# Optimization experiments

Measured on AMD Instinct MI355X. Metric: run time of the kernel, lower is better.

Reference implementation:

```python
"""Hybrid bidirectional encoder trunk: DEPTH layers of a Griffin-style gated parallel-branch token mixer.

Each layer runs, in order:
  1. a macaron half-step SwiGLU FFN;
  2. three parallel bidirectional token mixers on one RMSNorm-ed input:
     differential attention, multi-head latent attention, and windowed GQA with a sink logit;
  3. a 4-head cross-attention into the memory tokens;
  4. a second half-step SwiGLU FFN.
A final RMSNorm is applied after the last layer.

Inputs:
  x (BATCH, SEQ, D_MODEL) float32
  mem (BATCH, 256, D_MODEL) float32
  positions (BATCH, SEQ) int32
  per-layer weights stacked on a leading DEPTH axis.
Output: (BATCH, SEQ, D_MODEL).
"""
import math
import jax, jax.numpy as jnp
from jax import lax
import numpy as np

D_MODEL = 2048
BATCH = 1
SEQ = 8192
DEPTH = 4

BLOCK = 128
DIFF_HEADS = 8
DIFF_QK_DIM = 64
DIFF_V_DIM = 2 * DIFF_QK_DIM
MLA_HEADS = 8
MLA_Q_RANK = 512
MLA_KV_RANK = 512
MLA_NOPE = 128
MLA_ROPE = 64
MLA_V = 128
GQA_HEADS = 8
GQA_KV_HEADS = 2
GQA_GROUP = GQA_HEADS // GQA_KV_HEADS
GQA_DIM = 128
WINDOW = 128
N_BRANCH = 3
BRANCH_WIDTH = 1024
MEM_LEN = 256
XA_HEADS = 4
XA_DIM = 128
D_FF = 5632
ROPE_THETA = 10000.0
EPS = 1e-6
DIFF_SUBLN_EPS = 1e-5
NEG_INF = -1e30

DIFF_Q_COLS = DIFF_HEADS * 2 * DIFF_QK_DIM
DIFF_K_COLS = DIFF_HEADS * 2 * DIFF_QK_DIM
DIFF_V_COLS = DIFF_HEADS * DIFF_V_DIM
GQA_Q_COLS = GQA_HEADS * GQA_DIM
GQA_KV_COLS = GQA_KV_HEADS * GQA_DIM
IN_WIDTHS = (DIFF_Q_COLS, DIFF_K_COLS, DIFF_V_COLS, MLA_Q_RANK, MLA_KV_RANK, MLA_ROPE,
             GQA_Q_COLS, GQA_KV_COLS, GQA_KV_COLS)
D_IN = sum(IN_WIDTHS)
IN_SPLITS = tuple(int(v) for v in np.cumsum(IN_WIDTHS)[:-1])


def rms_norm(x, g, eps=EPS):
    xf = x.astype(jnp.float32)
    y = xf * lax.rsqrt(jnp.mean(xf * xf, axis=-1, keepdims=True) + eps)
    return (y * g.astype(jnp.float32)).astype(x.dtype)


def rope_tables(positions, dim):
    inv = ROPE_THETA ** (-jnp.arange(0, dim, 2, dtype=jnp.float32) / dim)
    ang = positions.astype(jnp.float32)[..., None] * inv
    return jnp.cos(ang), jnp.sin(ang)


def apply_rope(x, cos, sin):
    shape = cos.shape[:2] + (1,) * (x.ndim - 3) + cos.shape[-1:]
    c = cos.reshape(shape).astype(x.dtype)
    s = sin.reshape(shape).astype(x.dtype)
    x1, x2 = jnp.split(x, 2, axis=-1)
    return jnp.concatenate([x1 * c - x2 * s, x2 * c + x1 * s], axis=-1)


def to_query_blocks(t):
    b, s = t.shape[:2]
    t = t.reshape((b, s // BLOCK, BLOCK) + t.shape[2:])
    return jnp.moveaxis(t, 1, 0)


def from_query_blocks(t):
    t = jnp.moveaxis(t, 0, 1)
    return t.reshape((t.shape[0], t.shape[1] * t.shape[2]) + t.shape[3:])


def swiglu(x, w_gu, w_down):
    g, u = jnp.split(x @ w_gu, 2, axis=-1)
    return (jax.nn.silu(g) * u) @ w_down


def diff_attention(q, k, v, lam, sub_g, lambda_init):
    scale = DIFF_QK_DIM ** -0.5

    def block(qb):
        s = jnp.einsum('bqhcd,bkhcd->bhcqk', qb, k).astype(jnp.float32) * scale
        p = jax.nn.softmax(s, axis=-1)
        w = p[:, :, 0] - lam * p[:, :, 1]
        return jnp.einsum('bhqk,bkhd->bqhd', w.astype(v.dtype), v)

    o = from_query_blocks(lax.map(block, to_query_blocks(q)))
    o = rms_norm(o, sub_g, eps=DIFF_SUBLN_EPS) * (1.0 - lambda_init)
    return o.reshape(o.shape[:2] + (DIFF_HEADS * DIFF_V_DIM,))


def mla_attention(c_q, c_kv, k_rope, g_q, g_kv, w_uq, w_ukv, cos, sin):
    b, s = c_q.shape[:2]
    q = (rms_norm(c_q, g_q) @ w_uq).reshape(b, s, MLA_HEADS, MLA_NOPE + MLA_ROPE)
    q_nope = q[..., :MLA_NOPE]
    q_rope = apply_rope(q[..., MLA_NOPE:], cos, sin)
    kv = (rms_norm(c_kv, g_kv) @ w_ukv).reshape(b, s, MLA_HEADS, MLA_NOPE + MLA_V)
    k_nope = kv[..., :MLA_NOPE]
    v = kv[..., MLA_NOPE:]
    k_r = apply_rope(k_rope, cos, sin)
    scale = (MLA_NOPE + MLA_ROPE) ** -0.5

    def block(qs):
        qn, qr = qs
        sc = (jnp.einsum('bqhd,bkhd->bhqk', qn, k_nope).astype(jnp.float32)
              + jnp.einsum('bqhr,bkr->bhqk', qr, k_r).astype(jnp.float32)) * scale
        p = jax.nn.softmax(sc, axis=-1)
        return jnp.einsum('bhqk,bkhd->bqhd', p.astype(v.dtype), v)

    o = from_query_blocks(lax.map(block, (to_query_blocks(q_nope), to_query_blocks(q_rope))))
    return o.reshape(b, s, MLA_HEADS * MLA_V)


def window_gqa(q, k, v, sink):
    b, s = q.shape[:2]
    nb = s // BLOCK
    qb = q.reshape(b, nb, BLOCK, GQA_KV_HEADS, GQA_GROUP, GQA_DIM)

    def band(t):
        tb = t.reshape(b, nb, BLOCK, GQA_KV_HEADS, GQA_DIM)
        tp = jnp.pad(tb, ((0, 0), (1, 1), (0, 0), (0, 0), (0, 0)))
        return jnp.concatenate([tp[:, :-2], tp[:, 1:-1], tp[:, 2:]], axis=2)

    kb, vb = band(k), band(v)
    sc = jnp.einsum('bnqhgd,bnkhd->bnhgqk', qb, kb).astype(jnp.float32) * (GQA_DIM ** -0.5)
    r = jnp.arange(BLOCK)[:, None]
    c = jnp.arange(3 * BLOCK)[None, :]
    rel = c - BLOCK - r
    kpos = jnp.arange(nb)[:, None, None] * BLOCK - BLOCK + c
    valid = (jnp.abs(rel) <= WINDOW)[None] & (kpos >= 0) & (kpos < s)
    sc = jnp.where(valid[None, :, None, None], sc, NEG_INF)
    sink_col = jnp.broadcast_to(
        sink.astype(jnp.float32).reshape(1, 1, GQA_KV_HEADS, GQA_GROUP, 1, 1), sc.shape[:-1] + (1,))
    p = jax.nn.softmax(jnp.concatenate([sc, sink_col], axis=-1), axis=-1)[..., :-1]
    o = jnp.einsum('bnhgqk,bnkhd->bnqhgd', p.astype(v.dtype), vb)
    return o.reshape(b, s, GQA_HEADS * GQA_DIM)


def memory_cross_attention(hn, memn, wq, wkv, wo):
    b, s = hn.shape[:2]
    m = memn.shape[1]
    q = (hn @ wq).reshape(b, s, XA_HEADS, XA_DIM)
    kv = (memn @ wkv).reshape(b, m, 2, XA_HEADS, XA_DIM)
    sc = jnp.einsum('bqhd,bkhd->bhqk', q, kv[:, :, 0]).astype(jnp.float32) * (XA_DIM ** -0.5)
    p = jax.nn.softmax(sc, axis=-1)
    o = jnp.einsum('bhqk,bkhd->bqhd', p.astype(hn.dtype), kv[:, :, 1])
    return o.reshape(b, s, XA_HEADS * XA_DIM) @ wo


def setup_inputs(seed: int = 0) -> dict:
    key = jax.random.key(seed)
    ks = jax.random.split(key, 32)
    f32 = jnp.float32

    def w(k, shape, fan_in):
        return jax.random.normal(k, shape, f32) * (fan_in ** -0.5)

    def gain(k, shape):
        return 1.0 + 0.02 * jax.random.normal(k, shape, f32)

    L, D = DEPTH, D_MODEL
    return {
        'x': jax.random.normal(ks[0], (BATCH, SEQ, D), f32),
        'mem': jax.random.normal(ks[1], (BATCH, MEM_LEN, D), f32),
        'positions': jnp.broadcast_to(jnp.arange(SEQ, dtype=jnp.int32), (BATCH, SEQ)),
        'ffn1_norm': gain(ks[2], (L, D)),
        'ffn1_w_gu': w(ks[3], (L, D, 2 * D_FF), D),
        'ffn1_w_down': w(ks[4], (L, D_FF, D), D_FF),
        'mix_norm': gain(ks[5], (L, D)),
        'w_in': w(ks[6], (L, D, D_IN), D),
        'diff_lambda': 0.1 * jax.random.normal(ks[7], (L, 4, DIFF_QK_DIM), f32),
        'diff_subln': gain(ks[8], (L, DIFF_V_DIM)),
        'mla_q_norm': gain(ks[9], (L, MLA_Q_RANK)),
        'mla_kv_norm': gain(ks[10], (L, MLA_KV_RANK)),
        'mla_w_uq': w(ks[11], (L, MLA_Q_RANK, MLA_HEADS * (MLA_NOPE + MLA_ROPE)), MLA_Q_RANK),
        'mla_w_ukv': w(ks[12], (L, MLA_KV_RANK, MLA_HEADS * (MLA_NOPE + MLA_V)), MLA_KV_RANK),
        'gqa_sink': 0.5 * jax.random.normal(ks[13], (L, GQA_HEADS), f32),
        'w_branch': w(ks[14], (L, N_BRANCH, BRANCH_WIDTH, D), BRANCH_WIDTH),
        'w_gate': w(ks[15], (L, D, N_BRANCH * D), D),
        'b_gate': 0.02 * jax.random.normal(ks[16], (L, N_BRANCH * D), f32),
        'w_o': w(ks[17], (L, D, D), D),
        'xa_norm': gain(ks[18], (L, D)),
        'mem_norm': gain(ks[19], (L, D)),
        'xa_wq': w(ks[20], (L, D, XA_HEADS * XA_DIM), D),
        'xa_wkv': w(ks[21], (L, D, 2 * XA_HEADS * XA_DIM), D),
        'xa_wo': w(ks[22], (L, XA_HEADS * XA_DIM, D), XA_HEADS * XA_DIM),
        'ffn2_norm': gain(ks[23], (L, D)),
        'ffn2_w_gu': w(ks[24], (L, D, 2 * D_FF), D),
        'ffn2_w_down': w(ks[25], (L, D_FF, D), D_FF),
        'final_norm': gain(ks[26], (D,)),
    }


def reference(x, mem, positions, ffn1_norm, ffn1_w_gu, ffn1_w_down, mix_norm, w_in,
              diff_lambda, diff_subln, mla_q_norm, mla_kv_norm, mla_w_uq, mla_w_ukv,
              gqa_sink, w_branch, w_gate, b_gate, w_o, xa_norm, mem_norm, xa_wq, xa_wkv,
              xa_wo, ffn2_norm, ffn2_w_gu, ffn2_w_down, final_norm):
    b, s, d = x.shape
    cos64, sin64 = rope_tables(positions, DIFF_QK_DIM)
    cos128, sin128 = rope_tables(positions, GQA_DIM)
    h = x
    for l in range(DEPTH):
        lambda_init = 0.8 - 0.6 * math.exp(-0.3 * l)
        h = h + 0.5 * swiglu(rms_norm(h, ffn1_norm[l]), ffn1_w_gu[l], ffn1_w_down[l])

        u = rms_norm(h, mix_norm[l])
        dq, dk, dv, cq, ckv, kr, gq, gk, gv = jnp.split(u @ w_in[l], IN_SPLITS, axis=-1)

        dq = apply_rope(dq.reshape(b, s, DIFF_HEADS, 2, DIFF_QK_DIM), cos64, sin64)
        dk = apply_rope(dk.reshape(b, s, DIFF_HEADS, 2, DIFF_QK_DIM), cos64, sin64)
        dv = dv.reshape(b, s, DIFF_HEADS, DIFF_V_DIM)
        lp = diff_lambda[l].astype(jnp.float32)
        lam = jnp.exp(jnp.sum(lp[0] * lp[1])) - jnp.exp(jnp.sum(lp[2] * lp[3])) + lambda_init
        o_diff = diff_attention(dq, dk, dv, lam, diff_subln[l], lambda_init)

        o_mla = mla_attention(cq, ckv, kr, mla_q_norm[l], mla_kv_norm[l],
                              mla_w_uq[l], mla_w_ukv[l], cos64, sin64)

        gq = apply_rope(gq.reshape(b, s, GQA_HEADS, GQA_DIM), cos128, sin128)
        gk = apply_rope(gk.reshape(b, s, GQA_KV_HEADS, GQA_DIM), cos128, sin128)
        gv = gv.reshape(b, s, GQA_KV_HEADS, GQA_DIM)
        o_gqa = window_gqa(gq, gk, gv, gqa_sink[l])

        branches = jnp.stack([o_diff, o_mla, o_gqa], axis=2)
        gate = jax.nn.sigmoid((u @ w_gate[l] + b_gate[l]).astype(jnp.float32))
        gate = gate.astype(u.dtype).reshape(b, s, N_BRANCH, d)
        merged = jnp.sum(jnp.einsum('bsne,ned->bsnd', branches, w_branch[l]) * gate, axis=2)
        h = h + merged @ w_o[l]

        h = h + memory_cross_attention(rms_norm(h, xa_norm[l]), rms_norm(mem, mem_norm[l]),
                                       xa_wq[l], xa_wkv[l], xa_wo[l])

        h = h + 0.5 * swiglu(rms_norm(h, ffn2_norm[l]), ffn2_w_gu[l], ffn2_w_down[l])
    return rms_norm(h, final_norm)
```

## Files before the change

kernel.hip:

```cpp
#include <hip/hip_runtime.h>
#include <cstdio>
#include <cmath>
#include <cstdint>
#ifndef MK_PER_PHASE
#define MK_PER_PHASE 0
#endif
#ifndef MK_ONLY
#define MK_ONLY -1
#endif
#ifndef MK_DUP
#define MK_DUP -1
#endif
namespace pg8 {
#define PG8_LAS __attribute__((address_space(3)))
typedef unsigned short bf16_t;
typedef short bf16x8 __attribute__((ext_vector_type(8)));
typedef float f32x4 __attribute__((ext_vector_type(4)));
typedef unsigned u32x4 __attribute__((ext_vector_type(4)));
constexpr int BM = 256, BK = 64, HALF = 128, HTB = HALF * BK * 2, STAGE_BYTES = 8 * HTB, NXCD = 8, WGM = 8;

__host__ __device__ __forceinline__ int lds_byte(int r, int c) { const int st = (r >> 4) * 2 + (c >> 5), rr = r & 15, cc = c & 31, ob = rr * 64 + cc * 2; return st * 1024 + (ob ^ (((ob >> 9) & 1) << 5)); }
__host__ __device__ __forceinline__ void stage_rc(int b, int& R, int& C) { const int st = b / 1024, sb = b % 1024, swz = sb ^ (((sb >> 9) & 1) << 5); R = (st >> 1) * 16 + swz / 64; C = (st & 1) * 32 + (swz % 64) / 2; }
__host__ __device__ __forceinline__ int perm32(int rho) { const int n = rho >> 4, i = rho & 15; return 8 * (i >> 2) + 4 * n + (i & 3); }

struct Unit { int pm, pn; };
struct Gemm { const bf16_t* A; const bf16_t* Bt; int M, N, K; };

struct StaticOrder {
    int nM, nN, nwg, G, c;
    __host__ __device__ void init(int M, int N, int G_, int c_) { nM = M / BM; nN = N / BM; nwg = nM * nN; G = G_; c = c_; }
    __host__ __device__ bool map(int L, Unit& u) const {
        if (L >= nwg) return false;
        int wgid = (int)L; { const int q = nwg / NXCD, r = nwg % NXCD, xcd = wgid % NXCD, off = wgid / NXCD; wgid = (xcd < r ? xcd * (q + 1) : r * (q + 1) + (xcd - r) * q) + off; }
        const int nig = WGM * nN, gid = wgid / nig, fm = gid * WGM, gsz = (nM - fm) < WGM ? (nM - fm) : WGM;
        u.pm = fm + ((wgid % nig) % gsz); u.pn = (wgid % nig) / gsz; return true;
    }
    __host__ __device__ bool next(int i, Unit& u) const { return map(i * G + c, u); }
    __device__ __forceinline__ void a_ready(const Unit&) const {}
    __device__ __forceinline__ void done(const Unit&) const {}
};

__device__ __forceinline__ unsigned cvt_pk_bf16(float lo, float hi) { unsigned r; asm volatile("v_cvt_pk_bf16_f32 %0, %1, %2" : "=v"(r) : "v"(lo), "v"(hi)); return r; }
__device__ __forceinline__ u32x4 pack8(const f32x4 v0, const f32x4 v1) { u32x4 w; w.x = cvt_pk_bf16(v0[0], v0[1]); w.y = cvt_pk_bf16(v0[2], v0[3]); w.z = cvt_pk_bf16(v1[0], v1[1]); w.w = cvt_pk_bf16(v1[2], v1[3]); return w; }
__device__ __forceinline__ void unpack8(const u32x4 w, f32x4& v0, f32x4& v1) {
    v0[0] = __uint_as_float(w.x << 16); v0[1] = __uint_as_float(w.x & 0xffff0000u); v0[2] = __uint_as_float(w.y << 16); v0[3] = __uint_as_float(w.y & 0xffff0000u);
    v1[0] = __uint_as_float(w.z << 16); v1[1] = __uint_as_float(w.z & 0xffff0000u); v1[2] = __uint_as_float(w.w << 16); v1[3] = __uint_as_float(w.w & 0xffff0000u); }

template <class Epi, class Sched, bool ALIGN_EPI = true, bool SP2 = true>
__device__ __forceinline__ void gemm_phase(PG8_LAS unsigned char* lds, const Gemm g, const Sched& S, const Epi& E) {
    int tid = threadIdx.x; asm volatile("" : "+v"(tid));
    const int wid = __builtin_amdgcn_readfirstlane(tid >> 6), lane = tid & 63, wr = wid >> 2, wc = wid & 3, fr = lane & 15, fq = lane >> 4;
    const int K = g.K, nt = K / BK;
    unsigned voffA[2], voffB[2];
#pragma unroll
    for (int i = 0; i < 2; ++i) { int R, C; stage_rc(tid * 16 + i * 8192, R, C); const int Rb = Epi::PERM ? ((R & ~31) + perm32(R & 31)) : R;
        voffA[i] = (unsigned)(R * K + C) * 2u; voffB[i] = (unsigned)(Rb * K + C) * 2u; }
    const size_t kstep = (size_t)(BK * 2);
    const size_t hstep = (size_t)HALF * K * 2;
    const size_t tstep = 2 * hstep;
    const unsigned ldsw = (unsigned)wid * 1024u;
    const int aoff = lds_byte(wr * 64 + fr, fq * 8), boff = lds_byte(wc * 32 + fr, fq * 8);
#define PG8_SA(b, h) (((b) * 2 + (h)) * HTB)
#define PG8_SB(b, h) ((4 + (b) * 2 + (h)) * HTB)
#define PG8_STAGE(bufoff, gbase, voff) do { _Pragma("unroll") for (int _i = 0; _i < 2; ++_i) \
        __builtin_amdgcn_global_load_lds((const unsigned*)((const char*)(gbase) + (voff)[_i]), (PG8_LAS unsigned*)(lds + (bufoff) + ldsw + _i * 8192), 16, 0, 0); } while (0)
#define PG8_LDA(dst, b, h) do { _Pragma("unroll") for (int m = 0; m < 4; ++m) _Pragma("unroll") for (int k = 0; k < 2; ++k) dst[m][k] = *(const PG8_LAS bf16x8*)(lds + PG8_SA(b, h) + aoff + m * 2048 + k * 1024); } while (0)
#define PG8_LDB(dst, b, h) do { _Pragma("unroll") for (int n = 0; n < 2; ++n) _Pragma("unroll") for (int k = 0; k < 2; ++k) dst[n][k] = *(const PG8_LAS bf16x8*)(lds + PG8_SB(b, h) + boff + n * 2048 + k * 1024); } while (0)
#define PG8_MMA(ai, bj, At, Bt) do { __builtin_amdgcn_s_setprio(1); _Pragma("unroll") for (int m = 0; m < 4; ++m) _Pragma("unroll") for (int n = 0; n < 2; ++n) _Pragma("unroll") for (int k = 0; k < 2; ++k) \
        acc[ai][bj][m][n] = __builtin_amdgcn_mfma_f32_16x16x32_bf16(Bt[n][k], At[m][k], acc[ai][bj][m][n], 0, 0, 0); __builtin_amdgcn_s_setprio(0); } while (0)
#define PG8_WAIT_V(n) asm volatile("s_waitcnt vmcnt(" #n ")" ::: "memory")
#define PG8_WAIT_L(n) asm volatile("s_waitcnt lgkmcnt(" #n ")" ::: "memory")
#define PG8_BAR __builtin_amdgcn_s_barrier()
#define PG8_SCHED __builtin_amdgcn_sched_barrier(0)
    Unit cur, nxt; int ui = 0;
    if (!S.next(0, cur)) return;
    f32x4 acc[2][2][4][2];
#pragma unroll
    for (int a = 0; a < 2; ++a)
#pragma unroll
        for (int b = 0; b < 2; ++b)
#pragma unroll
            for (int m = 0; m < 4; ++m)
#pragma unroll
                for (int n = 0; n < 2; ++n) acc[a][b][m][n] = (f32x4){0.f, 0.f, 0.f, 0.f};
    bf16x8 At[4][2], B0[2][2], B1[2][2];
    const char* cA = (const char*)g.A + (size_t)cur.pm * tstep; const char* cB = (const char*)g.Bt + (size_t)cur.pn * tstep;
    S.a_ready(cur);
    if constexpr (SP2) {
        PG8_STAGE(PG8_SB(0, 0), cB, voffB); PG8_STAGE(PG8_SB(0, 1), cB + hstep, voffB); PG8_STAGE(PG8_SA(0, 0), cA, voffA); PG8_STAGE(PG8_SA(0, 1), cA + hstep, voffA);
        if (wr == 1) PG8_BAR;
        PG8_WAIT_V(2); PG8_BAR;
        PG8_STAGE(PG8_SB(1, 0), cB + kstep, voffB); PG8_STAGE(PG8_SA(1, 0), cA + kstep, voffA); PG8_STAGE(PG8_SB(1, 1), cB + hstep + kstep, voffB);
        PG8_WAIT_V(6); PG8_BAR;
    } else {
        PG8_STAGE(PG8_SB(0, 0), cB, voffB); PG8_STAGE(PG8_SA(0, 0), cA, voffA); PG8_STAGE(PG8_SB(0, 1), cB + hstep, voffB); PG8_STAGE(PG8_SA(0, 1), cA + hstep, voffA);
        if (wr == 1) PG8_BAR;
        PG8_WAIT_V(4); PG8_BAR;
        PG8_STAGE(PG8_SB(1, 0), cB + kstep, voffB); PG8_STAGE(PG8_SA(1, 0), cA + kstep, voffA); PG8_STAGE(PG8_SB(1, 1), cB + hstep + kstep, voffB);
        PG8_WAIT_V(6); PG8_BAR;
    }
    for (;;) {
        const bool has_next = S.next(ui + 1, nxt);
        const char* nA = has_next ? (const char*)g.A + (size_t)nxt.pm * tstep : cA; const char* nB = has_next ? (const char*)g.Bt + (size_t)nxt.pn * tstep : cB;
        for (int t = 0; t < nt; t += 2) {
            const bool last = (t == nt - 2);
            const char* a1 = cA + (size_t)(t + 1) * kstep;
            const char* a2 = last ? nA : cA + (size_t)(t + 2) * kstep; const char* b2 = last ? nB : cB + (size_t)(t + 2) * kstep;
            const char* a3 = a2 + kstep; const char* b3 = b2 + kstep;
            if (last && has_next) S.a_ready(nxt);
            if constexpr (SP2) {
            PG8_LDB(B0, 0, 0); PG8_LDB(B1, 0, 1); PG8_SCHED; PG8_LDA(At, 0, 0); PG8_STAGE(PG8_SA(1, 1), a1 + hstep, voffA);
            PG8_WAIT_V(8); PG8_WAIT_L(0); PG8_BAR; PG8_MMA(0, 0, At, B0); PG8_MMA(0, 1, At, B1); PG8_BAR; PG8_SCHED;
            PG8_LDA(At, 0, 1); PG8_STAGE(PG8_SB(0, 0), b2, voffB); PG8_STAGE(PG8_SB(0, 1), b2 + hstep, voffB); PG8_STAGE(PG8_SA(0, 0), a2, voffA);
            PG8_WAIT_V(8); PG8_WAIT_L(0); PG8_BAR; PG8_MMA(1, 0, At, B0); PG8_MMA(1, 1, At, B1); PG8_BAR; PG8_SCHED;
            PG8_LDB(B0, 1, 0); PG8_LDB(B1, 1, 1); PG8_SCHED; PG8_LDA(At, 1, 0); PG8_STAGE(PG8_SA(0, 1), a2 + hstep, voffA);
            PG8_WAIT_V(8); PG8_WAIT_L(0); PG8_BAR; PG8_MMA(0, 0, At, B0); PG8_MMA(0, 1, At, B1); PG8_BAR; PG8_SCHED;
            PG8_LDA(At, 1, 1); PG8_STAGE(PG8_SB(1, 0), b3, voffB); PG8_STAGE(PG8_SB(1, 1), b3 + hstep, voffB); PG8_STAGE(PG8_SA(1, 0), a3, voffA);
            PG8_WAIT_V(8); PG8_WAIT_L(0); PG8_BAR; PG8_MMA(1, 0, At, B0); PG8_MMA(1, 1, At, B1); PG8_BAR; PG8_SCHED;
            } else {
            PG8_LDB(B0, 0, 0); PG8_SCHED; PG8_LDA(At, 0, 0); PG8_STAGE(PG8_SA(1, 1), a1 + hstep, voffA);
            PG8_WAIT_L(8); PG8_BAR; PG8_WAIT_L(0); PG8_MMA(0, 0, At, B0); PG8_BAR; PG8_SCHED;
            PG8_LDB(B1, 0, 1); PG8_STAGE(PG8_SB(0, 0), b2, voffB);
            PG8_BAR; PG8_WAIT_L(0); PG8_MMA(0, 1, At, B1); PG8_BAR;
            PG8_LDA(At, 0, 1); PG8_STAGE(PG8_SA(0, 0), a2, voffA);
            PG8_BAR; PG8_WAIT_L(0); PG8_MMA(1, 0, At, B0); PG8_BAR; PG8_SCHED;
            PG8_STAGE(PG8_SB(0, 1), b2 + hstep, voffB);
            PG8_WAIT_V(6); PG8_BAR; PG8_MMA(1, 1, At, B1); PG8_BAR;
            PG8_LDB(B0, 1, 0); PG8_SCHED; PG8_LDA(At, 1, 0); PG8_STAGE(PG8_SA(0, 1), a2 + hstep, voffA);
            PG8_WAIT_L(8); PG8_BAR; PG8_WAIT_L(0); PG8_MMA(0, 0, At, B0); PG8_BAR; PG8_SCHED;
            PG8_LDB(B1, 1, 1); PG8_STAGE(PG8_SB(1, 0), b3, voffB);
            PG8_BAR; PG8_WAIT_L(0); PG8_MMA(0, 1, At, B1); PG8_BAR;
            PG8_LDA(At, 1, 1); PG8_STAGE(PG8_SA(1, 0), a3, voffA);
            PG8_BAR; PG8_WAIT_L(0); PG8_MMA(1, 0, At, B0); PG8_BAR; PG8_SCHED;
            PG8_STAGE(PG8_SB(1, 1), b3 + hstep, voffB);
            PG8_WAIT_V(6); PG8_BAR; PG8_MMA(1, 1, At, B1); PG8_BAR;
            }
        }
        if constexpr (ALIGN_EPI) { if (wr == 0) PG8_BAR; }
        E(acc, cur, wr, wc, fr, fq); S.done(cur);
        if (!has_next) break;
        bool keep = false;
        if constexpr (Epi::CHAIN) keep = E.keep(cur);
        if (!keep) {
#pragma unroll
        for (int a = 0; a < 2; ++a)
#pragma unroll
            for (int b = 0; b < 2; ++b)
#pragma unroll
                for (int m = 0; m < 4; ++m)
#pragma unroll
                    for (int n = 0; n < 2; ++n) acc[a][b][m][n] = (f32x4){0.f, 0.f, 0.f, 0.f};
        }
        cur = nxt; cA = nA; cB = nB; ++ui;
        if constexpr (ALIGN_EPI) { if (wr == 1) PG8_BAR; }
    }
    PG8_WAIT_V(0);
    if constexpr (!ALIGN_EPI) { if (wr == 0) PG8_BAR; }
    PG8_BAR;
#undef PG8_SA
#undef PG8_SB
#undef PG8_STAGE
#undef PG8_LDA
#undef PG8_LDB
#undef PG8_MMA
#undef PG8_WAIT_V
#undef PG8_WAIT_L
#undef PG8_BAR
#undef PG8_SCHED
}
}
namespace mk {
using pg8::bf16_t; using pg8::f32x4; using pg8::u32x4; using pg8::Unit; using pg8::pack8; using pg8::unpack8;
constexpr int S = 8192, D = 2048, DEPTH = 4, DFF = 5632, DIN = 5696, MEMLEN = 256;
constexpr int NIN = 12032;
constexpr float LOG2E = 1.4426950408889634f;

__device__ __forceinline__ float fast_sigmoid(float x) { return __builtin_amdgcn_rcpf(1.f + __builtin_amdgcn_exp2f(-x * LOG2E)); }


struct EpiSwiglu {
    static constexpr bool PERM = true, CHAIN = false;
    bf16_t* HID;
    __device__ __forceinline__ void operator()(f32x4 (&acc)[2][2][4][2], const Unit& u, int wr, int wc, int fr, int fq) const {
        const int row0 = u.pm * 256 + wr * 64 + fr, col = u.pn * 128 + wc * 32 + 8 * fq;
#pragma unroll
        for (int ai = 0; ai < 2; ++ai)
#pragma unroll
            for (int m = 0; m < 4; ++m) {
                f32x4 h0, h1;
#pragma unroll
                for (int j = 0; j < 4; ++j) { const float g0 = acc[ai][0][m][0][j], g1 = acc[ai][0][m][1][j];
                    h0[j] = g0 * fast_sigmoid(g0) * acc[ai][1][m][0][j]; h1[j] = g1 * fast_sigmoid(g1) * acc[ai][1][m][1][j]; }
                *(u32x4*)(HID + (size_t)(row0 + ai * 128 + m * 16) * DFF + col) = pack8(h0, h1);
            }
    }
};
struct EpiResid {
    static constexpr bool PERM = true, CHAIN = false;
    float* H; float alpha;
    __device__ __forceinline__ void operator()(f32x4 (&acc)[2][2][4][2], const Unit& u, int wr, int wc, int fr, int fq) const {
        const int row0 = u.pm * 256 + wr * 64 + fr, col0 = u.pn * 256 + wc * 32 + 8 * fq;
#pragma unroll
        for (int ai = 0; ai < 2; ++ai) {
            f32x4 h[4][2][2];
#pragma unroll
            for (int m = 0; m < 4; ++m) { const float* rp = H + (size_t)(row0 + ai * 128 + m * 16) * D + col0;
#pragma unroll
                for (int bj = 0; bj < 2; ++bj)
#pragma unroll
                    for (int n = 0; n < 2; ++n) h[m][bj][n] = *(const f32x4*)(rp + bj * 128 + 4 * n); }
#pragma unroll
            for (int m = 0; m < 4; ++m) { float* rp = H + (size_t)(row0 + ai * 128 + m * 16) * D + col0;
#pragma unroll
                for (int bj = 0; bj < 2; ++bj)
#pragma unroll
                    for (int n = 0; n < 2; ++n) *(f32x4*)(rp + bj * 128 + 4 * n) = h[m][bj][n] + acc[ai][bj][m][n] * alpha; }
        }
    }
};
struct EpiPlain {
    static constexpr bool PERM = true, CHAIN = false;
    bf16_t* O; int ldc; int npp;
    __device__ __forceinline__ void operator()(f32x4 (&acc)[2][2][4][2], const Unit& u, int wr, int wc, int fr, int fq) const {
        const int row0 = u.pm * 256 + wr * 64 + fr, col0 = (u.pn - u.pm * npp) * 256 + wc * 32 + 8 * fq;
#pragma unroll
        for (int ai = 0; ai < 2; ++ai)
#pragma unroll
            for (int m = 0; m < 4; ++m) { bf16_t* rp = O + (size_t)(row0 + ai * 128 + m * 16) * ldc + col0;
#pragma unroll
                for (int bj = 0; bj < 2; ++bj) *(u32x4*)(rp + bj * 128) = pack8(acc[ai][bj][m][0], acc[ai][bj][m][1]); }
    }
};
__device__ __forceinline__ void rope8(f32x4& v0, f32x4& v1, const float2* cs) {
    const f32x4 t0 = *(const f32x4*)cs, t1 = *(const f32x4*)(cs + 2);
    const f32x4 c = {t0[0], t0[2], t1[0], t1[2]}, s = {t0[1], t0[3], t1[1], t1[3]};
    const f32x4 y1 = v0 * c - v1 * s, y2 = v1 * c + v0 * s; v0 = y1; v1 = y2;
}
struct EpiIn {
    static constexpr bool PERM = true, CHAIN = false;
    bf16_t *QD, *KD, *VD, *CQR, *CKVR, *QG, *KG, *VG, *KM, *GATE; const float2 *cs64, *cs128; const float* bg;
    __device__ __forceinline__ void operator()(f32x4 (&acc)[2][2][4][2], const Unit& u, int wr, int wc, int fr, int fq) const {
        const int pn = u.pn, row0 = u.pm * 256 + wr * 64 + fr, c8 = wc * 32 + 8 * fq;
        int kind, ld, colt; bf16_t* base;
        if (pn < 4)        { kind = 1; base = QD;   ld = 1024; colt = 256 * pn; }
        else if (pn < 8)   { kind = 1; base = KD;   ld = 1024; colt = 256 * (pn - 4); }
        else if (pn < 12)  { kind = 0; base = VD;   ld = 1024; colt = 256 * (pn - 8); }
        else if (pn < 14)  { kind = 0; base = CQR;  ld = 512;  colt = 256 * (pn - 12); }
        else if (pn < 16)  { kind = 0; base = CKVR; ld = 512;  colt = 256 * (pn - 14); }
        else if (pn < 20)  { kind = 2; base = QG;   ld = 1024; colt = 256 * (pn - 16); }
        else if (pn == 20) { kind = 2; base = KG;   ld = 256;  colt = 0; }
        else if (pn == 21) { kind = 0; base = VG;   ld = 256;  colt = 0; }
        else if (pn == 22) { kind = 4; base = KM;   ld = 1536; colt = 0; }
        else               { kind = 3; base = GATE; ld = 6144; colt = 256 * (pn - 23); }
#pragma unroll
        for (int ai = 0; ai < 2; ++ai)
#pragma unroll
            for (int m = 0; m < 4; ++m) { const int row = row0 + ai * 128 + m * 16;
#pragma unroll
                for (int bj = 0; bj < 2; ++bj) { const int col = colt + bj * 128 + c8; f32x4 v0 = acc[ai][bj][m][0], v1 = acc[ai][bj][m][1];
                    if (kind == 1) rope8(v0, v1, cs64 + (size_t)row * 32 + ((col & 63) >> 3) * 4);
                    else if (kind == 2) rope8(v0, v1, cs128 + (size_t)row * 64 + ((col & 127) >> 3) * 4);
                    else if (kind == 3) { const f32x4 b0 = *(const f32x4*)(bg + col), b1 = *(const f32x4*)(bg + col + 4);
#pragma unroll
                        for (int j = 0; j < 4; ++j) { v0[j] = fmaxf(fast_sigmoid(v0[j] + b0[j]), 1e-20f); v1[j] = fmaxf(fast_sigmoid(v1[j] + b1[j]), 1e-20f); } }
                    if (kind == 4) {
                        if (bj == 0 && wc < 2) { rope8(v0, v1, cs64 + (size_t)row * 32 + (c8 >> 3) * 4); const u32x4 w = pack8(v0, v1);
#pragma unroll
                            for (int h = 0; h < 8; ++h) *(u32x4*)(KM + (size_t)row * 1536 + h * 192 + 128 + c8) = w; }
                    } else *(u32x4*)(base + (size_t)row * ld + col) = pack8(v0, v1);
                } }
    }
};
struct EpiMlaUp {
    static constexpr bool PERM = true, CHAIN = false;
    bf16_t *QM, *KM, *VM; const float2* cs64;
    __device__ __forceinline__ void operator()(f32x4 (&acc)[2][2][4][2], const Unit& u, int wr, int wc, int fr, int fq) const {
        const int c8 = wc * 32 + 8 * fq;
        if (u.pm < 32) {
            const int row0 = u.pm * 256 + wr * 64 + fr;
#pragma unroll
            for (int bj = 0; bj < 2; ++bj) { const int col = u.pn * 256 + bj * 128 + c8, p = col % 192; const bool rp = p >= 128; const int a = rp ? ((p - 128) >> 3) : 0;
#pragma unroll
                for (int ai = 0; ai < 2; ++ai)
#pragma unroll
                    for (int m = 0; m < 4; ++m) { const int row = row0 + ai * 128 + m * 16; f32x4 v0 = acc[ai][bj][m][0], v1 = acc[ai][bj][m][1];
                        if (rp) rope8(v0, v1, cs64 + (size_t)row * 32 + a * 4);
                        *(u32x4*)(QM + (size_t)row * 1536 + col) = pack8(v0, v1); } }
        } else {
            const int row0 = (u.pm - 32) * 256 + wr * 64 + fr, h = u.pn - 6;
#pragma unroll
            for (int ai = 0; ai < 2; ++ai)
#pragma unroll
                for (int m = 0; m < 4; ++m) { const int row = row0 + ai * 128 + m * 16;
                    *(u32x4*)(KM + (size_t)row * 1536 + h * 192 + c8) = pack8(acc[ai][0][m][0], acc[ai][0][m][1]);
                    *(u32x4*)(VM + (size_t)row * 1024 + h * 128 + c8) = pack8(acc[ai][1][m][0], acc[ai][1][m][1]); }
        }
    }
};
struct EpiBranch {
    static constexpr bool PERM = true, CHAIN = true;
    const bf16_t* GATE; bf16_t* MG;
    __device__ __forceinline__ bool keep(const Unit& u) const { return (u.pm >> 5) < 2; }
    __device__ __forceinline__ void operator()(f32x4 (&acc)[2][2][4][2], const Unit& u, int wr, int wc, int fr, int fq) const {
        const int n = u.pm >> 5, row0 = (u.pm & 31) * 256 + wr * 64 + fr, col0 = (u.pn - 8 * n) * 256 + wc * 32 + 8 * fq;
#pragma unroll
        for (int ai = 0; ai < 2; ++ai)
#pragma unroll
            for (int m = 0; m < 4; ++m) { const int row = row0 + ai * 128 + m * 16;
#pragma unroll
                for (int bj = 0; bj < 2; ++bj) { const int col = col0 + bj * 128;
                    f32x4 g0, g1; unpack8(*(const u32x4*)(GATE + (size_t)row * 6144 + n * 2048 + col), g0, g1);
                    if (n < 2) { f32x4 h0, h1; unpack8(*(const u32x4*)(GATE + (size_t)row * 6144 + (n + 1) * 2048 + col), h0, h1);
#pragma unroll
                        for (int j = 0; j < 4; ++j) { acc[ai][bj][m][0][j] *= g0[j] * __builtin_amdgcn_rcpf(h0[j]); acc[ai][bj][m][1][j] *= g1[j] * __builtin_amdgcn_rcpf(h1[j]); }
                    } else *(u32x4*)(MG + (size_t)row * D + col) = pack8(acc[ai][bj][m][0] * g0, acc[ai][bj][m][1] * g1);
                } }
    }
};

struct MlaOrder {
    int G, c;
    __device__ bool next(int i, Unit& u) const { const int L = i * G + c; if (L < 192) { u.pm = L & 31; u.pn = L >> 5; return true; } if (L < 448) { const int l2 = L - 192; u.pm = 32 + (l2 & 31); u.pn = 6 + (l2 >> 5); return true; } return false; }
    __device__ __forceinline__ void a_ready(const Unit&) const {}
    __device__ __forceinline__ void done(const Unit&) const {}
};
struct BranchOrder {
    pg8::StaticOrder so;
    __device__ bool next(int i, Unit& u) const { const int t = i / 3, n = i - 3 * t; if (!so.map(t * so.G + so.c, u)) return false; u.pm += 32 * n; u.pn += 8 * n; return true; }
    __device__ __forceinline__ void a_ready(const Unit&) const {}
    __device__ __forceinline__ void done(const Unit&) const {}
};
struct KvxOrder {
    int G, c;
    __device__ bool next(int i, Unit& u) const { const int L = i * G + c; if (L >= 16) return false; u.pm = L >> 2; u.pn = L; return true; }
    __device__ __forceinline__ void a_ready(const Unit&) const {}
    __device__ __forceinline__ void done(const Unit&) const {}
};
}
namespace at {
typedef unsigned short bf16;
using bf16x8 = __attribute__((ext_vector_type(8))) short;
using s16x4  = __attribute__((ext_vector_type(4))) short;
using f32x16 = __attribute__((ext_vector_type(16))) float;
using u32x4  = __attribute__((ext_vector_type(4))) unsigned;
constexpr int KVBLK = 64, SHM_V = KVBLK * 128 * 2;
constexpr float THR = 8.f;
#define AT_SBAR() __builtin_amdgcn_sched_barrier(0)
#ifndef AT_GRP
#define AT_GRP 0
#endif
__device__ __forceinline__ int crow(int r, int hi) { return (r & 3) + 8 * (r >> 2) + 4 * hi; }
__device__ __forceinline__ unsigned cvtpk(float lo, float hi) { unsigned r; asm volatile("v_cvt_pk_bf16_f32 %0, %1, %2" : "=v"(r) : "v"(lo), "v"(hi)); return r; }

template <bool WIN>
__device__ __forceinline__ void partialSM(f32x16& p0, f32x16& p1, float& m_reg, float& mn, float& alpha, float C, float thr_raw, int krel, int hi) {
  if (WIN) {
#pragma unroll
    for (int r = 0; r < 16; ++r) { const int d0 = krel + crow(r, hi), d1 = d0 + 32;
      if (d0 > 128 || d0 < -128) p0[r] = -1e30f; if (d1 > 128 || d1 < -128) p1[r] = -1e30f; }
  }
  float pmax = p0[0];
#pragma unroll
  for (int r = 1; r < 16; ++r) pmax = fmaxf(pmax, p0[r]);
#pragma unroll
  for (int r = 0; r < 16; ++r) pmax = fmaxf(pmax, p1[r]);
  { auto rr = __builtin_amdgcn_permlane32_swap(__float_as_uint(pmax), __float_as_uint(pmax), false, false);
    pmax = fmaxf(__uint_as_float(rr[0]), __uint_as_float(rr[1])); }
  if (__builtin_expect(__all(pmax - m_reg <= thr_raw), 1)) { mn = m_reg; alpha = 1.f; }
  else { mn = fmaxf(m_reg, pmax); alpha = __builtin_amdgcn_exp2f((m_reg - mn) * C); m_reg = mn; }
  const float mnC = -mn * C;
#pragma unroll
  for (int r = 0; r < 16; ++r) p0[r] = fmaf(p0[r], C, mnC);
#pragma unroll
  for (int r = 0; r < 16; ++r) p1[r] = fmaf(p1[r], C, mnC);
#pragma unroll
  for (int r = 0; r < 16; ++r) p0[r] = __builtin_amdgcn_exp2f(p0[r]);
}
__device__ __forceinline__ void finishSM(f32x16& p0, f32x16& p1, float alpha, float& l_reg, bf16x8& pa0, bf16x8& pa1, bf16x8& pa2, bf16x8& pa3) {
#pragma unroll
  for (int r = 0; r < 16; ++r) p1[r] = __builtin_amdgcn_exp2f(p1[r]);
  float ps = 0;
#pragma unroll
  for (int r = 0; r < 16; ++r) ps += p0[r];
#pragma unroll
  for (int r = 0; r < 16; ++r) ps += p1[r];
  { auto rr = __builtin_amdgcn_permlane32_swap(__float_as_uint(ps), __float_as_uint(ps), false, false);
    ps = __uint_as_float(rr[0]) + __uint_as_float(rr[1]); }
  l_reg = l_reg * alpha + ps;
#define AT_PK4(P, BASE, OUT) do { unsigned a0 = cvtpk(P[BASE + 0], P[BASE + 1]), a1 = cvtpk(P[BASE + 2], P[BASE + 3]);   \
    unsigned b0 = cvtpk(P[BASE + 4], P[BASE + 5]), b1 = cvtpk(P[BASE + 6], P[BASE + 7]);                              \
    auto r0 = __builtin_amdgcn_permlane32_swap(a0, b0, false, false); auto r1 = __builtin_amdgcn_permlane32_swap(a1, b1, false, false); \
    u32x4 w = {r0[0], r1[0], r0[1], r1[1]}; OUT = *reinterpret_cast<bf16x8*>(&w); } while (0)
  AT_PK4(p0, 0, pa0); AT_PK4(p0, 8, pa1); AT_PK4(p1, 0, pa2); AT_PK4(p1, 8, pa3);
#undef AT_PK4
}
template <int DQK> __device__ __forceinline__ int kswz_x(int row) { return DQK == 128 ? (row & 15) : ((row >> 1) & 7); }
template <int DQK> __device__ __forceinline__ int kswz(int row, int colB) { return row * (DQK * 2) + (colB ^ (kswz_x<DQK>(row) << 4)); }
template <int DQK, int QL, int GRP>
__device__ __forceinline__ void qkt(f32x16& p0, f32x16& p1, int ks  , const int (&kb)[8], const bf16x8* qr, int qa, int r32, int hi) {
  typedef const __attribute__((address_space(3))) bf16x8* lp;
  p0 = f32x16{}; p1 = f32x16{};
  if (QL > 0) asm volatile("" : "+v"(qa));
#pragma unroll
  for (int d0 = 0; d0 < DQK / 16; ++d0) { const int g = d0 >> 2, e = d0 & 3;
    const int ka = DQK == 128 ? kb[e + 4 * g] : kb[e] + g * 128;
    const bf16x8 b0 = *(lp)(uintptr_t)(unsigned)(ks + ka);
    const bf16x8 b1 = *(lp)(uintptr_t)(unsigned)(ks + ka + 32 * DQK * 2);
    bf16x8 q;
    if (d0 < DQK / 16 - QL) q = qr[d0]; else q = *(lp)(uintptr_t)(unsigned)(qa + (d0 - (DQK / 16 - QL)) * 1024);
    p0 = __builtin_amdgcn_mfma_f32_32x32x16_bf16(b0, q, p0, 0, 0, 0);
    p1 = __builtin_amdgcn_mfma_f32_32x32x16_bf16(b1, q, p1, 0, 0, 0);
    if (GRP > 0 && (d0 % (GRP > 0 ? GRP : 1)) == (GRP > 0 ? GRP : 1) - 1) AT_SBAR(); }
}
__device__ __forceinline__ int v_st(int k, int c) { const int kk = (k & ~0xC) | ((k & 4) << 1) | ((k & 8) >> 1); return ((kk >> 3) * 4 + (c >> 5)) * 512 + ((kk & 7) * 32 + (c & 31)) * 2; }
__device__ __forceinline__ int v_rd_base(int lane) { return ((lane & 3) << 3) | (((lane >> 2) & 3) << 6) | (((lane >> 4) & 1) << 5) | (((lane >> 5) & 1) << 8); }
constexpr int v_rd_off(int d0, int ks, int half) { return d0 * 512 + ks * 4096 + half * 2048; }
template <int OFF> __device__ __forceinline__ s16x4 tr_read(int vb) {
  s16x4 r; asm volatile("ds_read_b64_tr_b16 %0, %1 offset:%2" : "=&v"(r) : "v"(vb), "i"(OFF) : "memory"); return r;
}
template <int D0> __device__ __forceinline__ void pv_one(f32x16& od, int vb, bf16x8 pa0, bf16x8 pa1, bf16x8 pa2, bf16x8 pa3) {
  const s16x4 l0 = tr_read<v_rd_off(D0, 0, 0)>(vb), h0 = tr_read<v_rd_off(D0, 0, 1)>(vb), l1 = tr_read<v_rd_off(D0, 1, 0)>(vb), h1 = tr_read<v_rd_off(D0, 1, 1)>(vb);
  const s16x4 l2 = tr_read<v_rd_off(D0, 2, 0)>(vb), h2 = tr_read<v_rd_off(D0, 2, 1)>(vb), l3 = tr_read<v_rd_off(D0, 3, 0)>(vb), h3 = tr_read<v_rd_off(D0, 3, 1)>(vb);
  asm volatile("s_waitcnt lgkmcnt(0)" ::: "memory"); AT_SBAR();
#define AT_PK(L, H) (bf16x8){L[0], L[1], L[2], L[3], H[0], H[1], H[2], H[3]}
  od = __builtin_amdgcn_mfma_f32_32x32x16_bf16(pa0, AT_PK(l0, h0), od, 0, 0, 0);
  od = __builtin_amdgcn_mfma_f32_32x32x16_bf16(pa1, AT_PK(l1, h1), od, 0, 0, 0);
  od = __builtin_amdgcn_mfma_f32_32x32x16_bf16(pa2, AT_PK(l2, h2), od, 0, 0, 0);
  od = __builtin_amdgcn_mfma_f32_32x32x16_bf16(pa3, AT_PK(l3, h3), od, 0, 0, 0);
#undef AT_PK
}
__device__ __forceinline__ void pv_d0(f32x16* o, int vb, bf16x8 pa0, bf16x8 pa1, bf16x8 pa2, bf16x8 pa3) {
  pv_one<0>(o[0], vb, pa0, pa1, pa2, pa3); pv_one<1>(o[1], vb, pa0, pa1, pa2, pa3); pv_one<2>(o[2], vb, pa0, pa1, pa2, pa3); pv_one<3>(o[3], vb, pa0, pa1, pa2, pa3);
}

template <int DQK, bool WIN, int SDEPTH, int QL = 0>
__device__ __forceinline__ void attn_core(const bf16* __restrict__ Qb, int ldq, const bf16* __restrict__ Kh, int ldk, const bf16* __restrict__ Vh, int ldv,
                                          int NT, float C, float thr_raw, float m_init, float l_init, int qrel0, char* lds, f32x16 (&o)[4], float (&rli)[16]) {
  constexpr int SHM_K = KVBLK * DQK * 2, CPR = DQK / 8, NKC = DQK / 64;
  int tid = threadIdx.x; asm volatile("" : "+v"(tid));
  const int wid = tid >> 6, lane = tid & 63, r32 = lane & 31, hi = lane >> 5;
  char* V_lds = lds; char* K_lds = lds + 2 * SHM_V;
  float* ws = (float*)(lds + 2 * SHM_V + 2 * SHM_K) + wid * 64; float* li_l = ws; float* al_l = ws + 32;
  float m_reg = m_init, l_reg = l_init; bf16x8 qr[DQK / 16 - QL];
  char* qlds = lds + 2 * SHM_V + 2 * SHM_K + 2048 + wid * 4096 + lane * 16;
#pragma unroll
  for (int d = 0; d < 4; ++d) o[d] = f32x16{};
  const bf16* Qw = Qb + (long)(wid * 32 + r32) * ldq + hi * 8;
#pragma unroll
  for (int d0 = 0; d0 < DQK / 16 - QL; ++d0) qr[d0] = *reinterpret_cast<const bf16x8*>(Qw + d0 * 16);
  const int qme = qrel0 + wid * 32 + r32;
  const int sr = tid >> 4, sc = (tid & 15) * 8, vst0 = v_st(sr, sc), vst1 = v_st(32 + sr, sc);
  const unsigned vgo0 = (unsigned)(sr * ldv + sc) * 2u, vgo1 = vgo0 + 64u * (unsigned)ldv;
  unsigned kgo[NKC]; int klo[NKC];
#pragma unroll
  for (int i = 0; i < NKC; ++i) { const int id = tid + 512 * i, row = id / CPR, ch = id % CPR; kgo[i] = (unsigned)(row * ldk + ch * 8) * 2u; klo[i] = kswz<DQK>(row, ch * 16); }
  const int vb0 = (int)(uintptr_t)V_lds + v_rd_base(lane);
  const int ksa = (int)(uintptr_t)K_lds, qa0 = (int)(uintptr_t)qlds; int kb[8];
#pragma unroll
  for (int e = 0; e < 8; ++e) kb[e] = (DQK == 128 || e < 4) ? kswz<DQK>(r32, ((((e & 3) << 1) | hi) + 8 * (e >> 2)) << 4) : 0;
  struct { bf16x8 vs0, vs1, ks[NKC]; } sr_[SDEPTH];
#define AT_SLOAD(i, k0) do { const char* vb_ = (const char*)Vh + (size_t)(k0) * (size_t)ldv * 2; const char* kb_ = (const char*)Kh + (size_t)(k0) * (size_t)ldk * 2; \
    sr_[i].vs0 = *reinterpret_cast<const bf16x8*>(vb_ + vgo0); sr_[i].vs1 = *reinterpret_cast<const bf16x8*>(vb_ + vgo1); \
    _Pragma("unroll") for (int _c = 0; _c < NKC; ++_c) sr_[i].ks[_c] = *reinterpret_cast<const bf16x8*>(kb_ + kgo[_c]); } while (0)
#define AT_SWRITE(b, i) do { *(bf16x8*)(V_lds + (b) * SHM_V + vst0) = sr_[i].vs0; *(bf16x8*)(V_lds + (b) * SHM_V + vst1) = sr_[i].vs1; \
    _Pragma("unroll") for (int _c = 0; _c < NKC; ++_c) *(bf16x8*)(K_lds + (b) * SHM_K + klo[_c]) = sr_[i].ks[_c]; } while (0)
#define AT_SWAIT() do { if constexpr (SDEPTH == 2) asm volatile("s_waitcnt vmcnt(%0)" :: "n"(2 + NKC) : "memory"); else asm volatile("s_waitcnt vmcnt(0)" ::: "memory"); } while (0)
#define AT_RESC(a) do { if (__any((a) < 1.f)) { if (hi == 0) al_l[r32] = (a); asm volatile("s_waitcnt lgkmcnt(0)" ::: "memory"); \
    _Pragma("unroll") for (int d = 0; d < 4; ++d) _Pragma("unroll") for (int r = 0; r < 16; ++r) o[d][r] *= al_l[crow(r, hi)]; } } while (0)
  f32x16 pA0, pA1, pB0, pB1; float mnA, mnB, alA, alB; bf16x8 pa0, pa1, pa2, pa3;
  constexpr int SE = 0, SO = SDEPTH - 1;
  __syncthreads();
#pragma unroll
  for (int d0 = 0; d0 < QL; ++d0) *reinterpret_cast<bf16x8*>(qlds + d0 * 1024) = *reinterpret_cast<const bf16x8*>(Qw + (DQK / 16 - QL + d0) * 16);
  AT_SLOAD(SE, 0); asm volatile("s_waitcnt vmcnt(0)" ::: "memory"); AT_SWRITE(0, SE); __syncthreads();
  qkt<DQK, QL, AT_GRP>(pA0, pA1, ksa, kb, qr, qa0, r32, hi); partialSM<WIN>(pA0, pA1, m_reg, mnA, alA, C, thr_raw, 0 - qme, hi);
  AT_SLOAD(SO, KVBLK); if constexpr (SDEPTH == 2) { if (2 < NT) AT_SLOAD(SE, 2 * KVBLK); }
  if (SDEPTH == 2 && 2 < NT) AT_SWAIT(); else asm volatile("s_waitcnt vmcnt(0)" ::: "memory");
  AT_SWRITE(1, SO); __syncthreads();
  for (int j = 1; j + 1 < NT; j += 2) {
    AT_SBAR(); qkt<DQK, QL, AT_GRP>(pB0, pB1, ksa + SHM_K, kb, qr, qa0, r32, hi);
    finishSM(pA0, pA1, alA, l_reg, pa0, pa1, pa2, pa3); AT_SBAR();
    AT_SLOAD(SO, (j + SDEPTH) * KVBLK); AT_SBAR();
    pv_d0(o, vb0, pa0, pa1, pa2, pa3); partialSM<WIN>(pB0, pB1, m_reg, mnB, alB, C, thr_raw, j * KVBLK - qme, hi);
    __syncthreads(); AT_SWAIT(); AT_SWRITE(0, SE);
    AT_RESC(alB); __syncthreads();
    AT_SBAR(); qkt<DQK, QL, AT_GRP>(pA0, pA1, ksa, kb, qr, qa0, r32, hi);
    finishSM(pB0, pB1, alB, l_reg, pa0, pa1, pa2, pa3); AT_SBAR();
    if (SDEPTH == 1 || j + 3 < NT) AT_SLOAD(SE, (j + 1 + SDEPTH) * KVBLK); AT_SBAR();
    pv_d0(o, vb0 + SHM_V, pa0, pa1, pa2, pa3); partialSM<WIN>(pA0, pA1, m_reg, mnA, alA, C, thr_raw, (j + 1) * KVBLK - qme, hi);
    __syncthreads(); if (SDEPTH == 1 || j + 3 < NT) AT_SWAIT(); else asm volatile("s_waitcnt vmcnt(0)" ::: "memory");
    AT_SWRITE(1, SO);
    AT_RESC(alA); __syncthreads();
  }
  AT_SBAR(); qkt<DQK, QL, AT_GRP>(pB0, pB1, ksa + SHM_K, kb, qr, qa0, r32, hi);
  finishSM(pA0, pA1, alA, l_reg, pa0, pa1, pa2, pa3); AT_SBAR();
  pv_d0(o, vb0, pa0, pa1, pa2, pa3); partialSM<WIN>(pB0, pB1, m_reg, mnB, alB, C, thr_raw, (NT - 1) * KVBLK - qme, hi);
  __syncthreads(); AT_RESC(alB);
  finishSM(pB0, pB1, alB, l_reg, pa0, pa1, pa2, pa3); AT_SBAR();
  pv_d0(o, vb0 + SHM_V, pa0, pa1, pa2, pa3);
  if (hi == 0) li_l[r32] = l_reg; asm volatile("s_waitcnt lgkmcnt(0)" ::: "memory");
#pragma unroll
  for (int r = 0; r < 16; ++r) rli[r] = __builtin_amdgcn_rcpf(li_l[crow(r, hi)]);
#undef AT_SLOAD
#undef AT_SWRITE
#undef AT_SWAIT
#undef AT_RESC
}
template <int DQK, bool WIN>
__device__ __forceinline__ void attn_core1(const bf16* __restrict__ Qb, int ldq, const bf16* __restrict__ Kh, int ldk, const bf16* __restrict__ Vh, int ldv,
                                           int NT, float C, float thr_raw, float m_init, float l_init, int qrel0, char* lds, f32x16 (&o)[4], float (&rli)[16]) {
  constexpr int SHM_K = KVBLK * DQK * 2, CPR = DQK / 8, NKC = DQK / 64;
  int tid = threadIdx.x; asm volatile("" : "+v"(tid));
  const int wid = tid >> 6, lane = tid & 63, r32 = lane & 31, hi = lane >> 5;
  char* V_lds = lds; char* K_lds = lds + 2 * SHM_V;
  float* ws = (float*)(lds + 2 * SHM_V + 2 * SHM_K) + wid * 64; float* li_l = ws; float* al_l = ws + 32;
  float m_reg = m_init, l_reg = l_init; bf16x8 qr[DQK / 16];
#pragma unroll
  for (int d = 0; d < 4; ++d) o[d] = f32x16{};
  const bf16* Qw = Qb + (long)(wid * 32 + r32) * ldq + hi * 8;
#pragma unroll
  for (int d0 = 0; d0 < DQK / 16; ++d0) qr[d0] = *reinterpret_cast<const bf16x8*>(Qw + d0 * 16);
  const int qme = qrel0 + wid * 32 + r32;
  const int sr = tid >> 4, sc = (tid & 15) * 8, vst0 = v_st(sr, sc), vst1 = v_st(32 + sr, sc);
  const unsigned vgo0 = (unsigned)(sr * ldv + sc) * 2u, vgo1 = vgo0 + 64u * (unsigned)ldv;
  unsigned kgo[NKC]; int klo[NKC];
#pragma unroll
  for (int i = 0; i < NKC; ++i) { const int id = tid + 512 * i, row = id / CPR, ch = id % CPR; kgo[i] = (unsigned)(row * ldk + ch * 8) * 2u; klo[i] = kswz<DQK>(row, ch * 16); }
  const int vb0 = (int)(uintptr_t)V_lds + v_rd_base(lane);
  const int ksa = (int)(uintptr_t)K_lds; int kb[8];
#pragma unroll
  for (int e = 0; e < 8; ++e) kb[e] = (DQK == 128 || e < 4) ? kswz<DQK>(r32, ((((e & 3) << 1) | hi) + 8 * (e >> 2)) << 4) : 0;
  bf16x8 vs0, vs1, ks[NKC];
#define A1_LOAD(k0) do { const char* vb_ = (const char*)Vh + (size_t)(k0) * (size_t)ldv * 2; const char* kb_ = (const char*)Kh + (size_t)(k0) * (size_t)ldk * 2; \
    vs0 = *reinterpret_cast<const bf16x8*>(vb_ + vgo0); vs1 = *reinterpret_cast<const bf16x8*>(vb_ + vgo1); \
    _Pragma("unroll") for (int _c = 0; _c < NKC; ++_c) ks[_c] = *reinterpret_cast<const bf16x8*>(kb_ + kgo[_c]); } while (0)
#define A1_WRITE(b) do { *(bf16x8*)(V_lds + (b) * SHM_V + vst0) = vs0; *(bf16x8*)(V_lds + (b) * SHM_V + vst1) = vs1; \
    _Pragma("unroll") for (int _c = 0; _c < NKC; ++_c) *(bf16x8*)(K_lds + (b) * SHM_K + klo[_c]) = ks[_c]; } while (0)
  __syncthreads();
  A1_LOAD(0); A1_WRITE(0);
  if (NT > 1) A1_LOAD(KVBLK);
  __syncthreads();
  for (int j = 0; j < NT; ++j) {
    const int b = j & 1;
    f32x16 p0, p1; float mn, al; bf16x8 pa0, pa1, pa2, pa3;
    qkt<DQK, 0, AT_GRP>(p0, p1, ksa + b * SHM_K, kb, qr, 0, r32, hi);
    partialSM<WIN>(p0, p1, m_reg, mn, al, C, thr_raw, j * KVBLK - qme, hi);
    if (__any(al < 1.f)) { if (hi == 0) al_l[r32] = al; asm volatile("s_waitcnt lgkmcnt(0)" ::: "memory");
#pragma unroll
      for (int d = 0; d < 4; ++d)
#pragma unroll
        for (int r = 0; r < 16; ++r) o[d][r] *= al_l[crow(r, hi)]; }
    finishSM(p0, p1, al, l_reg, pa0, pa1, pa2, pa3);
    if (j + 1 < NT) { A1_WRITE(b ^ 1); if (j + 2 < NT) A1_LOAD((j + 2) * KVBLK); }
    AT_SBAR();
    pv_d0(o, vb0 + b * SHM_V, pa0, pa1, pa2, pa3);
    __syncthreads();
  }
  if (hi == 0) li_l[r32] = l_reg; asm volatile("s_waitcnt lgkmcnt(0)" ::: "memory");
#pragma unroll
  for (int r = 0; r < 16; ++r) rli[r] = __builtin_amdgcn_rcpf(li_l[crow(r, hi)]);
#undef A1_LOAD
#undef A1_WRITE
}
template <int DQK, bool WIN>
__device__ __forceinline__ void attn_core2(const bf16* __restrict__ Qb, int ldq, const bf16* __restrict__ Kh, int ldk, const bf16* __restrict__ Vh, int ldv,
                                           int NT, float C, float thr_raw, float m_init, float l_init, int qrel0, char* lds, f32x16 (&o)[4], float (&rli)[16]) {
  constexpr int SHM_K = KVBLK * DQK * 2, CPR = DQK / 8, NKC = DQK / 64;
  int tid = threadIdx.x; asm volatile("" : "+v"(tid));
  const int wid = __builtin_amdgcn_readfirstlane(tid >> 6), lane = tid & 63, r32 = lane & 31, hi = lane >> 5, grp = wid >> 2;
  char* V_lds = lds; char* K_lds = lds + 3 * SHM_V;
  float* ws = (float*)(lds + 3 * SHM_V + 2 * SHM_K) + wid * 64; float* li_l = ws; float* al_l = ws + 32;
  float m_reg = m_init, l_reg = l_init; bf16x8 qr[DQK / 16];
#pragma unroll
  for (int d = 0; d < 4; ++d) o[d] = f32x16{};
  const bf16* Qw = Qb + (long)(wid * 32 + r32) * ldq + hi * 8;
#pragma unroll
  for (int d0 = 0; d0 < DQK / 16; ++d0) qr[d0] = *reinterpret_cast<const bf16x8*>(Qw + d0 * 16);
  const int qme = qrel0 + wid * 32 + r32;
  const int sr = tid >> 4, sc = (tid & 15) * 8, vst0 = v_st(sr, sc), vst1 = v_st(32 + sr, sc);
  const unsigned vgo0 = (unsigned)(sr * ldv + sc) * 2u, vgo1 = vgo0 + 64u * (unsigned)ldv;
  unsigned kgo[NKC]; int klo[NKC];
#pragma unroll
  for (int i = 0; i < NKC; ++i) { const int id = tid + 512 * i, row = id / CPR, ch = id % CPR; kgo[i] = (unsigned)(row * ldk + ch * 8) * 2u; klo[i] = kswz<DQK>(row, ch * 16); }
  const int vb0 = (int)(uintptr_t)V_lds + v_rd_base(lane);
  const int ksa = (int)(uintptr_t)K_lds; int kb[8];
#pragma unroll
  for (int e = 0; e < 8; ++e) kb[e] = (DQK == 128 || e < 4) ? kswz<DQK>(r32, ((((e & 3) << 1) | hi) + 8 * (e >> 2)) << 4) : 0;
  bf16x8 vs0, vs1, ks[NKC];
  f32x16 p0, p1; float mn, al = 1.f; bf16x8 pa0, pa1, pa2, pa3;
#define C2_LOAD(k0) do { const char* vb_ = (const char*)Vh + (size_t)(k0) * (size_t)ldv * 2; const char* kb_ = (const char*)Kh + (size_t)(k0) * (size_t)ldk * 2; \
    vs0 = *reinterpret_cast<const bf16x8*>(vb_ + vgo0); vs1 = *reinterpret_cast<const bf16x8*>(vb_ + vgo1); \
    _Pragma("unroll") for (int _c = 0; _c < NKC; ++_c) ks[_c] = *reinterpret_cast<const bf16x8*>(kb_ + kgo[_c]); } while (0)
#define C2_WRITE(kbuf, vbuf) do { *(bf16x8*)(V_lds + (vbuf) * SHM_V + vst0) = vs0; *(bf16x8*)(V_lds + (vbuf) * SHM_V + vst1) = vs1; \
    _Pragma("unroll") for (int _c = 0; _c < NKC; ++_c) *(bf16x8*)(K_lds + (kbuf) * SHM_K + klo[_c]) = ks[_c]; } while (0)
#define C2_QKSM(j, kbuf) do { qkt<DQK, 0, AT_GRP>(p0, p1, ksa + (kbuf) * SHM_K, kb, qr, 0, r32, hi); \
    partialSM<WIN>(p0, p1, m_reg, mn, al, C, thr_raw, (j) * KVBLK - qme, hi); finishSM(p0, p1, al, l_reg, pa0, pa1, pa2, pa3); } while (0)
#define C2_RESC() do { if (__any(al < 1.f)) { if (hi == 0) al_l[r32] = al; asm volatile("s_waitcnt lgkmcnt(0)" ::: "memory"); \
    _Pragma("unroll") for (int d = 0; d < 4; ++d) _Pragma("unroll") for (int r = 0; r < 16; ++r) o[d][r] *= al_l[crow(r, hi)]; } } while (0)
#define C2_STAGE(j, kbuf, vnext) do { if ((j) + 1 < NT) { C2_WRITE((kbuf) ^ 1, vnext); if ((j) + 2 < NT) C2_LOAD(((j) + 2) * KVBLK); } } while (0)
  __syncthreads();
  C2_LOAD(0); C2_WRITE(0, 0);
  if (NT > 1) C2_LOAD(KVBLK);
  __syncthreads();
  int vprev = 2, vcur = 0, vnext = 1;
  for (int j = 0; j < NT; ++j) {
    const int kbuf = j & 1;
    if (grp == 0) {
      C2_QKSM(j, kbuf);
      C2_STAGE(j, kbuf, vnext);
      C2_RESC(); AT_SBAR();
      pv_d0(o, vb0 + vcur * SHM_V, pa0, pa1, pa2, pa3);
    } else {
      if (j > 0) { C2_RESC(); AT_SBAR(); pv_d0(o, vb0 + vprev * SHM_V, pa0, pa1, pa2, pa3); }
      AT_SBAR();
      C2_QKSM(j, kbuf);
      C2_STAGE(j, kbuf, vnext);
    }
    asm volatile("s_waitcnt lgkmcnt(0)" ::: "memory"); __builtin_amdgcn_s_barrier(); asm volatile("" ::: "memory");
    const int t_ = vprev; vprev = vcur; vcur = vnext; vnext = t_;
  }
  if (grp == 1) { C2_RESC(); AT_SBAR(); pv_d0(o, vb0 + vprev * SHM_V, pa0, pa1, pa2, pa3); }
  if (hi == 0) li_l[r32] = l_reg; asm volatile("s_waitcnt lgkmcnt(0)" ::: "memory");
#pragma unroll
  for (int r = 0; r < 16; ++r) rli[r] = __builtin_amdgcn_rcpf(li_l[crow(r, hi)]);
#undef C2_LOAD
#undef C2_WRITE
#undef C2_QKSM
#undef C2_RESC
#undef C2_STAGE
}
__device__ __forceinline__ void store_o(bf16* Ob, int ldo, const f32x16 (&o)[4], const float (&rli)[16]) {
  int tid = threadIdx.x; asm volatile("" : "+v"(tid));
  const int wid = tid >> 6, lane = tid & 63, r32 = lane & 31, hi = lane >> 5;
  bf16* Ow = Ob + (long)(wid * 32) * ldo + r32;
#pragma unroll
  for (int r = 0; r < 16; ++r) { const int orow = crow(r, hi);
#pragma unroll
    for (int d0 = 0; d0 < 4; ++d0) Ow[(long)orow * ldo + d0 * 32] = (bf16)(cvtpk(o[d0][r] * rli[r], 0.f) & 0xffffu); }
}
}
namespace mk {
#define GAS __attribute__((address_space(1)))
#define LAS __attribute__((address_space(3)))
constexpr size_t MiB = 1u << 20;
constexpr size_t al256(size_t x) { return (x + 255) & ~(size_t)255; }
constexpr size_t WS_CTL = 0, CTL_ZERO_BYTES = 1 * MiB;
constexpr size_t WS_CS64 = WS_CTL + CTL_ZERO_BYTES;
constexpr size_t WS_CS128 = WS_CS64 + (size_t)S * 32 * 8;
constexpr size_t WS_H = WS_CS128 + (size_t)S * 64 * 8;
constexpr size_t WS_AN = WS_H + (size_t)S * D * 4;
constexpr size_t WS_HID = WS_AN + (size_t)S * D * 2;
constexpr size_t WS_QD = WS_HID + (size_t)S * DFF * 2;
constexpr size_t WS_KD = WS_QD + (size_t)S * 1024 * 2, WS_VD = WS_KD + (size_t)S * 1024 * 2;
constexpr size_t WS_CQR = WS_VD + (size_t)S * 1024 * 2, WS_CKVR = WS_CQR + (size_t)S * 512 * 2;
constexpr size_t WS_ACQ = WS_CKVR + (size_t)S * 512 * 2;
constexpr size_t WS_QG = WS_ACQ + (size_t)2 * S * 512 * 2, WS_KG = WS_QG + (size_t)S * 1024 * 2, WS_VG = WS_KG + (size_t)S * 256 * 2;
constexpr size_t WS_QM = WS_VG + (size_t)S * 256 * 2, WS_KM = WS_QM + (size_t)S * 1536 * 2, WS_VM = WS_KM + (size_t)S * 1536 * 2;
constexpr size_t WS_GATE = WS_VM + (size_t)S * 1024 * 2;
constexpr size_t WS_OB = WS_GATE + (size_t)S * 6144 * 2;
constexpr size_t WS_MG = WS_OB + (size_t)3 * S * 1024 * 2;
constexpr size_t WS_ATMP = WS_MG + (size_t)S * D * 2;
constexpr size_t WS_QX = WS_ATMP + (size_t)256 * 64 * 512 * 4, WS_OX = WS_QX + (size_t)S * 512 * 2;
constexpr size_t WS_MEMN = WS_OX + (size_t)S * 512 * 2;
constexpr size_t WS_KVX = WS_MEMN + (size_t)4 * 256 * D * 2;
constexpr size_t WS_WXKV = WS_KVX + (size_t)4 * 256 * 1024 * 2;
constexpr size_t WS_LW = WS_WXKV + (size_t)4 * 1024 * D * 2;
constexpr size_t LW_GU1 = 0, LW_DN1 = LW_GU1 + (size_t)2 * DFF * D, LW_IN = LW_DN1 + (size_t)D * DFF, LW_UQKV = LW_IN + (size_t)NIN * D, LW_BR = LW_UQKV + (size_t)(1536 + 2048) * 512,
                 LW_WO = LW_BR + (size_t)3 * D * 1024, LW_XQ = LW_WO + (size_t)D * D, LW_XO = LW_XQ + (size_t)512 * D, LW_GU2 = LW_XO + (size_t)D * 512, LW_DN2 = LW_GU2 + (size_t)2 * DFF * D,
                 LW_ELEMS = LW_DN2 + (size_t)D * DFF;
constexpr size_t WS_END = WS_LW + 4 * LW_ELEMS * 2;
constexpr int CW_BAR = 4096;
constexpr int RING_BYTES = 131072, MISC_OFF = RING_BYTES + 320, LDS_BYTES = 147456;
constexpr int NWAVES = 8;

typedef unsigned v4u __attribute__((ext_vector_type(4)));
#define LDS_WAIT() asm volatile("s_waitcnt lgkmcnt(0)" ::: "memory")
__device__ __forceinline__ unsigned f2bf(float f) { unsigned u = __builtin_bit_cast(unsigned, f); return (u + 0x7fffu + ((u >> 16) & 1u)) >> 16; }
__device__ __forceinline__ unsigned pk2(float lo, float hi) { return f2bf(lo) | (f2bf(hi) << 16); }
__device__ __forceinline__ float wave_sum(float v) {
#pragma unroll
    for (int o = 1; o < 64; o <<= 1) v += __shfl_xor(v, o);
    return v;
}

#define XB_TMO      128
#define XB_XCNT(j)  (256  + 64 * (j))
#define XB_XSUB(j)  (1280 + 64 * (j))
#define XB_XGEN(j)  (2304 + 64 * (j))
#define XB_TOP      3328
#define XB_TOPGEN   3392
#define XCD_BAR_WORDS 3456
#define XB_SPIN_CAP (1u << 18)
__device__ __forceinline__ unsigned xb_ld(unsigned* p)              { return __hip_atomic_load(p, __ATOMIC_RELAXED, __HIP_MEMORY_SCOPE_AGENT); }
__device__ __forceinline__ unsigned xb_add(unsigned* p, unsigned v) { return __hip_atomic_fetch_add(p, v, __ATOMIC_RELAXED, __HIP_MEMORY_SCOPE_AGENT); }
__device__ __forceinline__ unsigned xb_xcc_id() { return (unsigned)__builtin_amdgcn_s_getreg((3 << 11) | 20) & 0xFu; }
#define XB_SPIN(cond, bar) do { unsigned _sp = 0; while (cond) { __builtin_amdgcn_s_sleep(1); \
    if ((++_sp & 255u) == 0u) { if (xb_ld(&(bar)[XB_TMO])) break; if (_sp > XB_SPIN_CAP) { atomicAdd(&(bar)[XB_TMO], 1u); break; } } } } while (0)
struct XcdBarrier { unsigned* bar; unsigned x; volatile LAS unsigned* st; };
__device__ __forceinline__ XcdBarrier xcd_barrier_post(unsigned* bar, volatile LAS unsigned* st) {
    XcdBarrier b; b.bar = bar; b.x = xb_xcc_id(); b.st = st;
    if (threadIdx.x == 0) (void)xb_add(&bar[XB_XCNT(b.x)], 1u);
    return b;
}
__device__ __forceinline__ void xcd_barrier_complete(unsigned* bar, unsigned x, unsigned& nloc, unsigned& nx) {
    const unsigned G = gridDim.x * gridDim.y * gridDim.z;
    unsigned sum, cnt, mine, sp = 0u;
    for (;;) {
        sum = 0u; cnt = 0u; mine = 0u;
#pragma unroll
        for (unsigned j = 0; j < 16; ++j) { const unsigned c = xb_ld(&bar[XB_XCNT(j)]); sum += c; cnt += (c > 0u) ? 1u : 0u; mine = (j == x) ? c : mine; }
        if (sum == G) break;
        __builtin_amdgcn_s_sleep(1);
        if ((++sp & 255u) == 0u) { if (xb_ld(&bar[XB_TMO])) break; if (sp > XB_SPIN_CAP) { atomicAdd(&bar[XB_TMO], 1u); break; } }
    }
    nloc = mine > 0u ? mine : 1u; nx = cnt > 0u ? cnt : 1u;
}
__device__ __forceinline__ void xcd_barrier(const XcdBarrier& b) {
    asm volatile("s_waitcnt vmcnt(0)" ::: "memory");
    __syncthreads();
    if (threadIdx.x == 0) {
        unsigned* bar = b.bar; asm volatile("" : "+s"(bar));
        __builtin_amdgcn_s_waitcnt(0);
        unsigned nloc = b.st[0], nx = b.st[1];
        if (nloc == 0u) { xcd_barrier_complete(bar, b.x, nloc, nx); b.st[0] = nloc; b.st[1] = nx; }
        const unsigned old = xb_add(&bar[XB_XSUB(b.x)], 1u);
        const unsigned gen = old / nloc;
        if (old + 1u == (gen + 1u) * nloc) {
            __builtin_amdgcn_fence(__ATOMIC_RELEASE, "agent");
            asm volatile("s_waitcnt vmcnt(0)" ::: "memory");
            const unsigned og = xb_add(&bar[XB_TOP], 1u);
            const unsigned tg = og / nx;
            if (og + 1u == (tg + 1u) * nx) xb_add(&bar[XB_TOPGEN], 1u);
            else XB_SPIN(xb_ld(&bar[XB_TOPGEN]) == tg, bar);
            __builtin_amdgcn_fence(__ATOMIC_ACQUIRE, "agent");
            xb_add(&bar[XB_XGEN(b.x)], 1u);
            asm volatile("s_waitcnt vmcnt(0)" ::: "memory");
        } else {
            XB_SPIN(xb_ld(&bar[XB_XGEN(b.x)]) == gen, bar);
            __builtin_amdgcn_fence(__ATOMIC_ACQUIRE, "agent");
            asm volatile("s_waitcnt vmcnt(0)" ::: "memory");
        }
    }
    __syncthreads();
}

struct Args { const void* in[28]; float* out; unsigned char* ws; int ph_lo, ph_hi; };

__device__ __forceinline__ int perm64(int p) { const int a = p >> 3, j = p & 7; return j < 4 ? 4 * a + j : 32 + 4 * a + (j - 4); }
__device__ __forceinline__ int perm128(int p) { const int a = p >> 3, j = p & 7; return j < 4 ? 4 * a + j : 64 + 4 * a + (j - 4); }
__device__ __forceinline__ int srccol(int kind, int n) {
    if (kind == 0) return n;
    if (kind == 1) { const int pn = n >> 8, j = n & 255; return j < 128 ? pn * 128 + j : DFF + pn * 128 + (j - 128); }
    if (kind == 2) {
        if (n < 2048) return (n & ~63) + perm64(n & 63);
        if (n < 4096) return n;
        if (n < 5376) { const int m = n - 4096; return 4160 + (m & ~127) + perm128(m & 127); }
        if (n < 5632) return 5440 + (n - 5376);
        const int j = n - 5632; return j < 64 ? 4096 + perm64(j) : -1;
    }
    { const int h = n / 192, p = n - 192 * h; return p < 128 ? n : h * 192 + 128 + perm64(p - 128); }
}
__device__ __forceinline__ void cvt_matrix(const float* W, int ldw, int K, int Nd, bf16_t* WT, int kind, const float* gain, LAS float* scr, int gw, int NGW, int lane) {
    const int nblk = Nd / 32, items = (K / 64) * nblk;
    const int l8 = lane & 7, r8 = lane >> 3;
    f32x4 v[8];
    int it = gw;
#define CVT_LOAD(item) do { const int kb_ = (item) / nblk, nb_ = (item) - kb_ * nblk; const int sc_ = srccol(kind, 32 * nb_ + 4 * l8); \
        const float* wp_ = W + (size_t)(64 * kb_ + r8) * ldw + (sc_ >= 0 ? sc_ : 0); \
        _Pragma("unroll") for (int i = 0; i < 8; ++i) { v[i] = *(const f32x4*)(wp_ + (size_t)(8 * i) * ldw); if (sc_ < 0) v[i] = (f32x4){0.f, 0.f, 0.f, 0.f}; } } while (0)
    if (it < items) CVT_LOAD(it);
    while (it < items) {
        const int kb = it / nblk, nb = it - kb * nblk, k0 = 64 * kb, n0 = 32 * nb;
#pragma unroll
        for (int i = 0; i < 8; ++i) { const int kk = 8 * i + r8; f32x4 x = v[i]; if (gain) x = x * gain[k0 + kk];
            LAS float* d = scr + kk * 33 + 4 * l8; d[0] = x[0]; d[1] = x[1]; d[2] = x[2]; d[3] = x[3]; }
        const int nit = it + NGW;
        if (nit < items) CVT_LOAD(nit);
        LDS_WAIT(); asm volatile("" ::: "memory");
#pragma unroll
        for (int j = 0; j < 4; ++j) { const int n = r8 + 8 * j; const LAS float* s = scr + (8 * l8) * 33 + n;
            v4u o; o.x = pg8::cvt_pk_bf16(s[0 * 33], s[1 * 33]); o.y = pg8::cvt_pk_bf16(s[2 * 33], s[3 * 33]); o.z = pg8::cvt_pk_bf16(s[4 * 33], s[5 * 33]); o.w = pg8::cvt_pk_bf16(s[6 * 33], s[7 * 33]);
            *(v4u*)(WT + (size_t)(n0 + n) * K + k0 + 8 * l8) = o; }
        LDS_WAIT(); asm volatile("" ::: "memory");
        it = nit;
    }
#undef CVT_LOAD
}
__device__ __forceinline__ void norm_row_bf16(const float* xrow, const float* g, bf16_t* orow, int lane) {
    const f32x4* xr = (const f32x4*)xrow + lane; const f32x4* gr = (const f32x4*)g + lane;
    f32x4 v[8]; float s = 0.f;
#pragma unroll
    for (int j = 0; j < 8; ++j) { v[j] = xr[64 * j]; s += (v[j][0] * v[j][0] + v[j][1] * v[j][1]) + (v[j][2] * v[j][2] + v[j][3] * v[j][3]); }
    const float r = rsqrtf(wave_sum(s) * (1.f / D) + 1e-6f);
    unsigned long long* o8 = (unsigned long long*)orow + lane;
#pragma unroll
    for (int j = 0; j < 8; ++j) { const f32x4 gg = gr[64 * j]; o8[64 * j] = (unsigned long long)pk2(v[j][0] * r * gg[0], v[j][1] * r * gg[1]) | ((unsigned long long)pk2(v[j][2] * r * gg[2], v[j][3] * r * gg[3]) << 32); }
}
__device__ __forceinline__ void norm_row_f32(const float* xrow, const float* g, float* orow, int lane) {
    const f32x4* xr = (const f32x4*)xrow + lane; const f32x4* gr = (const f32x4*)g + lane;
    f32x4 v[8]; float s = 0.f;
#pragma unroll
    for (int j = 0; j < 8; ++j) { v[j] = xr[64 * j]; s += (v[j][0] * v[j][0] + v[j][1] * v[j][1]) + (v[j][2] * v[j][2] + v[j][3] * v[j][3]); }
    const float r = rsqrtf(wave_sum(s) * (1.f / D) + 1e-6f);
    f32x4* o = (f32x4*)orow + lane;
#pragma unroll
    for (int j = 0; j < 8; ++j) o[64 * j] = v[j] * r * gr[64 * j];
}
__device__ __forceinline__ void norm_phase(const float* H, const float* g, bf16_t* AN, int gw, int NGW, int lane) {
    for (int m = gw; m < S; m += NGW) norm_row_bf16(H + (size_t)m * D, g, AN + (size_t)m * D, lane);
}
__device__ __forceinline__ void mla_norm_phase(const bf16_t* CQR, const bf16_t* CKVR, const float* gq, const float* gkv, bf16_t* ACQ, int gw, int NGW, int lane) {
    for (int m = gw; m < 2 * S; m += NGW) {
        const bool kv = m >= S; const int row = kv ? m - S : m;
        const bf16_t* src = (kv ? CKVR : CQR) + (size_t)row * 512 + lane * 8; const float* g = (kv ? gkv : gq) + lane * 8;
        f32x4 v0, v1; unpack8(*(const u32x4*)src, v0, v1);
        const float s = (v0[0] * v0[0] + v0[1] * v0[1]) + (v0[2] * v0[2] + v0[3] * v0[3]) + (v1[0] * v1[0] + v1[1] * v1[1]) + (v1[2] * v1[2] + v1[3] * v1[3]);
        const float r = rsqrtf(wave_sum(s) * (1.f / 512.f) + 1e-6f);
        const f32x4 g0 = *(const f32x4*)g, g1 = *(const f32x4*)(g + 4);
        *(u32x4*)(ACQ + (size_t)m * 512 + lane * 8) = pack8(v0 * r * g0, v1 * r * g1);
    }
}

#ifndef SD_DIFF
#define SD_DIFF 2
#endif
#ifndef QL_MLA
#define QL_MLA 4
#endif
#ifndef SD_MLA
#define SD_MLA 1
#endif
#ifndef SD_GQA
#define SD_GQA 1
#endif
#ifndef SD_X
#define SD_X 2
#endif
constexpr float C_DIFF = 0.125f * LOG2E, C_MLA = 0.07216878364870323f * LOG2E, C_128 = 0.08838834764831845f * LOG2E;
__device__ __forceinline__ void diff_unit(const bf16_t* QD, const bf16_t* KD, const bf16_t* VD, float* atmp, bf16_t* OB0, const float* subln, float lam, float one_m_li, int h, int qb, char* lds) {
    int tid = threadIdx.x; asm volatile("" : "+v"(tid));
    const int lane = tid & 63, r32 = lane & 31;
    at::f32x16 o[4]; float rli[16];
    f32x4* tp = (f32x4*)(atmp + ((size_t)blockIdx.x * 512 + tid) * 64);
    for (int c = 0; c < 2; ++c) {
        at::attn_core<64, false, SD_DIFF>(QD + (size_t)qb * 256 * 1024 + (2 * h + c) * 64, 1024, KD + (2 * h + c) * 64, 1024, VD + h * 128, 1024, S / 64, C_DIFF, at::THR / 0.125f, -1e30f, 0.f, 0, lds, o, rli);
        if (c == 0) {
#pragma unroll
            for (int d0 = 0; d0 < 4; ++d0)
#pragma unroll
                for (int r4 = 0; r4 < 4; ++r4) tp[d0 * 4 + r4] = (f32x4){o[d0][4 * r4] * rli[4 * r4], o[d0][4 * r4 + 1] * rli[4 * r4 + 1], o[d0][4 * r4 + 2] * rli[4 * r4 + 2], o[d0][4 * r4 + 3] * rli[4 * r4 + 3]};
        }
    }
    float ss[16];
#pragma unroll
    for (int r = 0; r < 16; ++r) ss[r] = 0.f;
#pragma unroll
    for (int d0 = 0; d0 < 4; ++d0) {
#pragma unroll
        for (int r4 = 0; r4 < 4; ++r4) { const f32x4 t = tp[d0 * 4 + r4];
#pragma unroll
            for (int j = 0; j < 4; ++j) { const int r = 4 * r4 + j; const float v = t[j] - lam * (o[d0][r] * rli[r]); o[d0][r] = v; ss[r] += v * v; } }
        asm volatile("" ::: "memory"); }
#pragma unroll
    for (int r = 0; r < 16; ++r) { float s = ss[r]; s += __shfl_xor(s, 1); s += __shfl_xor(s, 2); s += __shfl_xor(s, 4); s += __shfl_xor(s, 8); s += __shfl_xor(s, 16);
        rli[r] = rsqrtf(s * (1.f / 128.f) + 1e-5f) * one_m_li; }
#pragma unroll
    for (int d0 = 0; d0 < 4; ++d0) { const float g = subln[d0 * 32 + r32];
#pragma unroll
        for (int r = 0; r < 16; ++r) o[d0][r] *= g; }
    at::store_o(OB0 + (size_t)qb * 256 * 1024 + h * 128, 1024, o, rli);
}
__device__ __forceinline__ void mla_unit(const bf16_t* QM, const bf16_t* KM, const bf16_t* VM, bf16_t* OB1, int h, int qb, char* lds) {
    at::f32x16 o[4]; float rli[16];
    at::attn_core1<192, false>(QM + (size_t)qb * 256 * 1536 + h * 192, 1536, KM + h * 192, 1536, VM + h * 128, 1024, S / 64, C_MLA, at::THR / 0.07216878364870323f, -1e30f, 0.f, 0, lds, o, rli);
    at::store_o(OB1 + (size_t)qb * 256 * 1024 + h * 128, 1024, o, rli);
}
__device__ __forceinline__ void gqa_unit(const bf16_t* QG, const bf16_t* KG, const bf16_t* VG, bf16_t* OB2, const float* sink, int h, int qb, char* lds) {
    at::f32x16 o[4]; float rli[16];
    int k0 = qb * 256 - 128; if (k0 < 0) k0 = 0; int k1 = qb * 256 + 384; if (k1 > S) k1 = S;
    const int kvh = h >> 2;
    at::attn_core<128, true, SD_GQA>(QG + (size_t)qb * 256 * 1024 + h * 128, 1024, KG + (size_t)k0 * 256 + kvh * 128, 256, VG + (size_t)k0 * 256 + kvh * 128, 256, (k1 - k0) / 64, C_128,
                             at::THR / 0.08838834764831845f, sink[h] / 0.08838834764831845f, 1.f, qb * 256 - k0, lds, o, rli);
    at::store_o(OB2 + (size_t)qb * 256 * 1024 + h * 128, 1024, o, rli);
}
__device__ __forceinline__ void xattn_unit(const bf16_t* QX, const bf16_t* KVX, bf16_t* OX, int h, int qb, char* lds) {
    at::f32x16 o[4]; float rli[16];
    at::attn_core<128, false, SD_X>(QX + (size_t)qb * 256 * 512 + h * 128, 512, KVX + h * 128, 1024, KVX + 512 + h * 128, 1024, MEMLEN / 64, C_128, at::THR / 0.08838834764831845f, -1e30f, 0.f, 0, lds, o, rli);
    at::store_o(OX + (size_t)qb * 256 * 512 + h * 128, 512, o, rli);
}

constexpr int PH_PER_LAYER = 17, N_PHASES = 2 + DEPTH * PH_PER_LAYER;

__device__ __forceinline__ unsigned char* ldptr(volatile LAS unsigned* PT, int i) {
    const unsigned lo = PT[2 * i], hi = PT[2 * i + 1];
    return (unsigned char*)(((unsigned long long)(unsigned)__builtin_amdgcn_readfirstlane((int)hi) << 32) | (unsigned)__builtin_amdgcn_readfirstlane((int)lo));
}
#define PIN(i) ((const float*)ldptr(PT, (i)))
#define WSP(T, off) ((T*)(ws + (off)))
#define PHASE_BEGIN() int tid = threadIdx.x; asm volatile("" : "+v"(tid)); const int lane = tid & 63, wave = __builtin_amdgcn_readfirstlane(tid >> 6), gw = bx * NWAVES + wave; \
    unsigned char* ws = ldptr(PT, 29); (void)lane; (void)gw; (void)ws

__device__ __forceinline__ bool in_rng(int k, int lo, int hi) { asm volatile("" : "+s"(k)); return lo <= k && k < hi; }
__global__ void __launch_bounds__(NWAVES * 64, 2) mega(Args args) {
    extern __shared__ __attribute__((aligned(16))) unsigned char lds_raw[];
    LAS unsigned char* lds = (LAS unsigned char*)lds_raw;
    volatile LAS unsigned* MISC = (volatile LAS unsigned*)(lds + MISC_OFF);
    volatile LAS unsigned* PT = (volatile LAS unsigned*)(lds + MISC_OFF + 256);
    const int G = gridDim.x, bx = blockIdx.x, NGW = G * NWAVES;
    for (int u = threadIdx.x; u < (LDS_BYTES - RING_BYTES) / 4; u += NWAVES * 64) ((LAS unsigned*)(lds + RING_BYTES))[u] = 0u;
    __syncthreads();
    if (threadIdx.x == 0) {
#define PT_SET(i, p) do { const unsigned long long v_ = (unsigned long long)(p); PT[2 * (i)] = (unsigned)v_; PT[2 * (i) + 1] = (unsigned)(v_ >> 32); } while (0)
        PT_SET(0, args.in[0]); PT_SET(1, args.in[1]); PT_SET(2, args.in[2]); PT_SET(3, args.in[3]); PT_SET(4, args.in[4]); PT_SET(5, args.in[5]); PT_SET(6, args.in[6]);
        PT_SET(7, args.in[7]); PT_SET(8, args.in[8]); PT_SET(9, args.in[9]); PT_SET(10, args.in[10]); PT_SET(11, args.in[11]); PT_SET(12, args.in[12]); PT_SET(13, args.in[13]);
        PT_SET(14, args.in[14]); PT_SET(15, args.in[15]); PT_SET(16, args.in[16]); PT_SET(17, args.in[17]); PT_SET(18, args.in[18]); PT_SET(19, args.in[19]); PT_SET(20, args.in[20]);
        PT_SET(21, args.in[21]); PT_SET(22, args.in[22]); PT_SET(23, args.in[23]); PT_SET(24, args.in[24]); PT_SET(25, args.in[25]); PT_SET(26, args.in[26]); PT_SET(27, args.in[27]);
        PT_SET(28, args.out); PT_SET(29, args.ws);
#undef PT_SET
    }
    __syncthreads();
#if MK_PER_PHASE
#define GRID_BAR() do { } while (0)
#else
    XcdBarrier bar = xcd_barrier_post((unsigned*)(args.ws + WS_CTL) + CW_BAR, MISC + 8);
#define GRID_BAR() xcd_barrier(bar)
#endif
    const int lo = args.ph_lo, hi = args.ph_hi;
#define IN(k) in_rng((k), lo, hi)
#define PH_ON(j) (MK_ONLY < 0 || MK_ONLY == (j))
#define BOTH(k) (IN(k) && IN((k) + 1))

    if (PH_ON(0) && IN(0)) {
        PHASE_BEGIN();
        LAS float* scr = (LAS float*)(lds + wave * 16384);
        bf16_t* LW = WSP(bf16_t, WS_LW); bf16_t* WXKV = WSP(bf16_t, WS_WXKV); bf16_t* MEMN = WSP(bf16_t, WS_MEMN);
        for (int rep = 0; rep < (MK_DUP == 100 ? 2 : 1); ++rep)
        for (int l = 0; l < DEPTH; ++l) {
            bf16_t* lw = LW + (size_t)l * LW_ELEMS;
            cvt_matrix(PIN(4) + (size_t)l * D * 2 * DFF, 2 * DFF, D, 2 * DFF, lw + LW_GU1, 1, nullptr, scr, gw, NGW, lane);
            cvt_matrix(PIN(5) + (size_t)l * DFF * D, D, DFF, D, lw + LW_DN1, 0, nullptr, scr, gw, NGW, lane);
            cvt_matrix(PIN(7) + (size_t)l * D * DIN, DIN, D, 5888, lw + LW_IN, 2, nullptr, scr, gw, NGW, lane);
            cvt_matrix(PIN(16) + (size_t)l * D * 3 * D, 3 * D, D, 3 * D, lw + LW_IN + (size_t)5888 * D, 0, nullptr, scr, gw, NGW, lane);
            cvt_matrix(PIN(12) + (size_t)l * 512 * 1536, 1536, 512, 1536, lw + LW_UQKV, 3, nullptr, scr, gw, NGW, lane);
            cvt_matrix(PIN(13) + (size_t)l * 512 * 2048, 2048, 512, 2048, lw + LW_UQKV + (size_t)1536 * 512, 0, nullptr, scr, gw, NGW, lane);
            for (int n = 0; n < 3; ++n) cvt_matrix(PIN(15) + ((size_t)l * 3 + n) * 1024 * D, D, 1024, D, lw + LW_BR + (size_t)n * D * 1024, 0, nullptr, scr, gw, NGW, lane);
            cvt_matrix(PIN(18) + (size_t)l * D * D, D, D, D, lw + LW_WO, 0, nullptr, scr, gw, NGW, lane);
            cvt_matrix(PIN(21) + (size_t)l * D * 512, 512, D, 512, lw + LW_XQ, 0, nullptr, scr, gw, NGW, lane);
            cvt_matrix(PIN(22) + (size_t)l * D * 1024, 1024, D, 1024, WXKV + (size_t)l * 1024 * D, 0, nullptr, scr, gw, NGW, lane);
            cvt_matrix(PIN(23) + (size_t)l * 512 * D, D, 512, D, lw + LW_XO, 0, nullptr, scr, gw, NGW, lane);
            cvt_matrix(PIN(25) + (size_t)l * D * 2 * DFF, 2 * DFF, D, 2 * DFF, lw + LW_GU2, 1, nullptr, scr, gw, NGW, lane);
            cvt_matrix(PIN(26) + (size_t)l * DFF * D, D, DFF, D, lw + LW_DN2, 0, nullptr, scr, gw, NGW, lane);
            for (int m = gw; m < MEMLEN; m += NGW) norm_row_bf16(PIN(1) + (size_t)m * D, PIN(20) + (size_t)l * D, MEMN + ((size_t)l * MEMLEN + m) * D, lane);
        }
        { float2* CS64 = WSP(float2, WS_CS64); float2* CS128 = WSP(float2, WS_CS128); const int* pos = (const int*)PIN(2);
          for (int idx = bx * 512 + tid; idx < S * 96; idx += G * 512) {
            const int s = idx / 96, j = idx - 96 * s; const int dim = j < 32 ? 64 : 128, i = j < 32 ? j : j - 32;
            const float inv = powf(10000.0f, -((float)(2 * i) / (float)dim)); const float ang = (float)pos[s] * inv;
            const float2 v = make_float2(cosf(ang), sinf(ang));
            if (j < 32) CS64[s * 32 + i] = v; else CS128[s * 64 + i] = v; } }
        { const float* x = PIN(0); float* H = WSP(float, WS_H); bf16_t* AN = WSP(bf16_t, WS_AN); const float* g0 = PIN(3);
          for (int m = gw; m < S; m += NGW) {
            const f32x4* xr = (const f32x4*)(x + (size_t)m * D) + lane; f32x4* hr = (f32x4*)(H + (size_t)m * D) + lane;
#pragma unroll
            for (int j = 0; j < 8; ++j) hr[64 * j] = xr[64 * j];
            norm_row_bf16(x + (size_t)m * D, g0, AN + (size_t)m * D, lane); } }
        if (BOTH(0)) GRID_BAR();
    }
    if (PH_ON(1) && IN(1)) {
        PHASE_BEGIN();
        pg8::Gemm g{WSP(bf16_t, WS_MEMN), WSP(bf16_t, WS_WXKV), 4 * MEMLEN, 4 * 1024, D}; KvxOrder O{G, bx}; EpiPlain E{WSP(bf16_t, WS_KVX), 1024, 4};
        pg8::gemm_phase<EpiPlain, KvxOrder>(lds, g, O, E);
        if (BOTH(1)) GRID_BAR();
    }
    for (int l = 0; l < DEPTH; ++l) {
        const int pb = 2 + l * PH_PER_LAYER;
        const float lambda_init = 0.8f - 0.6f * expf(-0.3f * (float)l);
#define NREP(j) ((MK_DUP == (j) && l == 0) ? 2 : 1)
#define LWP(off) (WSP(bf16_t, WS_LW) + (size_t)l * LW_ELEMS + (off))
        for (int rep = 0; rep < NREP(0); ++rep) if (PH_ON(2 + 0) && IN(pb + 0)) {
            PHASE_BEGIN();
            pg8::Gemm g{WSP(bf16_t, WS_AN), LWP(LW_GU1), S, 2 * DFF, D}; pg8::StaticOrder O; O.init(S, 2 * DFF, G, bx); EpiSwiglu E{WSP(bf16_t, WS_HID)};
            pg8::gemm_phase<EpiSwiglu, pg8::StaticOrder>(lds, g, O, E);
            if (BOTH(pb + 0)) GRID_BAR();
        }
        for (int rep = 0; rep < NREP(1); ++rep) if (PH_ON(2 + 1) && IN(pb + 1)) {
            PHASE_BEGIN();
            pg8::Gemm g{WSP(bf16_t, WS_HID), LWP(LW_DN1), S, D, DFF}; pg8::StaticOrder O; O.init(S, D, G, bx); EpiResid E{WSP(float, WS_H), rep ? 0.f : 0.5f};
            pg8::gemm_phase<EpiResid, pg8::StaticOrder>(lds, g, O, E);
            if (BOTH(pb + 1)) GRID_BAR();
        }
        for (int rep = 0; rep < NREP(2); ++rep) if (PH_ON(2 + 2) && IN(pb + 2)) { PHASE_BEGIN(); norm_phase(WSP(float, WS_H), PIN(6) + (size_t)l * D, WSP(bf16_t, WS_AN), gw, NGW, lane); if (BOTH(pb + 2)) GRID_BAR(); }
        for (int rep = 0; rep < NREP(3); ++rep) if (PH_ON(2 + 3) && IN(pb + 3)) {
            PHASE_BEGIN();
            pg8::Gemm g{WSP(bf16_t, WS_AN), LWP(LW_IN), S, NIN, D}; pg8::StaticOrder O; O.init(S, NIN, G, bx);
            EpiIn E{WSP(bf16_t, WS_QD), WSP(bf16_t, WS_KD), WSP(bf16_t, WS_VD), WSP(bf16_t, WS_CQR), WSP(bf16_t, WS_CKVR), WSP(bf16_t, WS_QG), WSP(bf16_t, WS_KG), WSP(bf16_t, WS_VG), WSP(bf16_t, WS_KM),
                    WSP(bf16_t, WS_GATE), WSP(float2, WS_CS64), WSP(float2, WS_CS128), PIN(17) + (size_t)l * 3 * D};
            pg8::gemm_phase<EpiIn, pg8::StaticOrder>(lds, g, O, E);
            if (BOTH(pb + 3)) GRID_BAR();
        }
        for (int rep = 0; rep < NREP(4); ++rep) if (PH_ON(2 + 4) && IN(pb + 4)) { PHASE_BEGIN(); mla_norm_phase(WSP(bf16_t, WS_CQR), WSP(bf16_t, WS_CKVR), PIN(10) + (size_t)l * 512, PIN(11) + (size_t)l * 512, WSP(bf16_t, WS_ACQ), gw, NGW, lane); if (BOTH(pb + 4)) GRID_BAR(); }
        for (int rep = 0; rep < NREP(5); ++rep) if (PH_ON(2 + 5) && IN(pb + 5)) {
            PHASE_BEGIN();
            pg8::Gemm g{WSP(bf16_t, WS_ACQ), LWP(LW_UQKV), 2 * S, 1536 + 2048, 512}; MlaOrder O{G, bx}; EpiMlaUp E{WSP(bf16_t, WS_QM), WSP(bf16_t, WS_KM), WSP(bf16_t, WS_VM), WSP(float2, WS_CS64)};
            pg8::gemm_phase<EpiMlaUp, MlaOrder>(lds, g, O, E);
            if (BOTH(pb + 5)) GRID_BAR();
        }
        for (int rep = 0; rep < NREP(6); ++rep) if (PH_ON(2 + 6) && IN(pb + 6)) {
            { PHASE_BEGIN();
              const float* lp = PIN(8) + (size_t)l * 256;
              const float lam = expf(wave_sum(lp[lane] * lp[64 + lane])) - expf(wave_sum(lp[128 + lane] * lp[192 + lane])) + lambda_init;
              for (int r2 = 0; r2 < NREP(60); ++r2) for (int L = bx; L < 256; L += G) diff_unit(WSP(bf16_t, WS_QD), WSP(bf16_t, WS_KD), WSP(bf16_t, WS_VD), WSP(float, WS_ATMP), WSP(bf16_t, WS_OB), PIN(9) + (size_t)l * 128, lam, 1.f - lambda_init, L & 7, L >> 3, (char*)lds_raw); }
            { PHASE_BEGIN();
              for (int r2 = 0; r2 < NREP(61); ++r2) for (int L = bx; L < 256; L += G) mla_unit(WSP(bf16_t, WS_QM), WSP(bf16_t, WS_KM), WSP(bf16_t, WS_VM), WSP(bf16_t, WS_OB) + (size_t)S * 1024, L & 7, L >> 3, (char*)lds_raw); }
            { PHASE_BEGIN();
              for (int r2 = 0; r2 < NREP(62); ++r2) for (int L = bx; L < 256; L += G) gqa_unit(WSP(bf16_t, WS_QG), WSP(bf16_t, WS_KG), WSP(bf16_t, WS_VG), WSP(bf16_t, WS_OB) + (size_t)2 * S * 1024, PIN(14) + (size_t)l * 8, L & 7, L >> 3, (char*)lds_raw); }
            __syncthreads();
            if (BOTH(pb + 6)) GRID_BAR();
        }
        for (int rep = 0; rep < NREP(7); ++rep) if (PH_ON(2 + 7) && IN(pb + 7)) {
            PHASE_BEGIN();
            pg8::Gemm g{WSP(bf16_t, WS_OB), LWP(LW_BR), 3 * S, 3 * D, 1024}; BranchOrder O; O.so.init(S, D, G, bx); EpiBranch E{WSP(bf16_t, WS_GATE), WSP(bf16_t, WS_MG)};
            pg8::gemm_phase<EpiBranch, BranchOrder>(lds, g, O, E);
            if (BOTH(pb + 7)) GRID_BAR();
        }
        for (int rep = 0; rep < NREP(8); ++rep) if (PH_ON(2 + 8) && IN(pb + 8)) {
            PHASE_BEGIN();
            pg8::Gemm g{WSP(bf16_t, WS_MG), LWP(LW_WO), S, D, D}; pg8::StaticOrder O; O.init(S, D, G, bx); EpiResid E{WSP(float, WS_H), rep ? 0.f : 1.f};
            pg8::gemm_phase<EpiResid, pg8::StaticOrder>(lds, g, O, E);
            if (BOTH(pb + 8)) GRID_BAR();
        }
        for (int rep = 0; rep < NREP(9); ++rep) if (PH_ON(2 + 9) && IN(pb + 9)) { PHASE_BEGIN(); norm_phase(WSP(float, WS_H), PIN(19) + (size_t)l * D, WSP(bf16_t, WS_AN), gw, NGW, lane); if (BOTH(pb + 9)) GRID_BAR(); }
        for (int rep = 0; rep < NREP(10); ++rep) if (PH_ON(2 + 10) && IN(pb + 10)) {
            PHASE_BEGIN();
            pg8::Gemm g{WSP(bf16_t, WS_AN), LWP(LW_XQ), S, 512, D}; pg8::StaticOrder O; O.init(S, 512, G, bx); EpiPlain E{WSP(bf16_t, WS_QX), 512, 0};
            pg8::gemm_phase<EpiPlain, pg8::StaticOrder>(lds, g, O, E);
            if (BOTH(pb + 10)) GRID_BAR();
        }
        for (int rep = 0; rep < NREP(11); ++rep) if (PH_ON(2 + 11) && IN(pb + 11)) {
            PHASE_BEGIN();
            for (int L = bx; L < 128; L += G) xattn_unit(WSP(bf16_t, WS_QX), WSP(bf16_t, WS_KVX) + (size_t)l * MEMLEN * 1024, WSP(bf16_t, WS_OX), L & 3, L >> 2, (char*)lds_raw);
            __syncthreads();
            if (BOTH(pb + 11)) GRID_BAR();
        }
        for (int rep = 0; rep < NREP(12); ++rep) if (PH_ON(2 + 12) && IN(pb + 12)) {
            PHASE_BEGIN();
            pg8::Gemm g{WSP(bf16_t, WS_OX), LWP(LW_XO), S, D, 512}; pg8::StaticOrder O; O.init(S, D, G, bx); EpiResid E{WSP(float, WS_H), rep ? 0.f : 1.f};
            pg8::gemm_phase<EpiResid, pg8::StaticOrder>(lds, g, O, E);
            if (BOTH(pb + 12)) GRID_BAR();
        }
        for (int rep = 0; rep < NREP(13); ++rep) if (PH_ON(2 + 13) && IN(pb + 13)) { PHASE_BEGIN(); norm_phase(WSP(float, WS_H), PIN(24) + (size_t)l * D, WSP(bf16_t, WS_AN), gw, NGW, lane); if (BOTH(pb + 13)) GRID_BAR(); }
        for (int rep = 0; rep < NREP(14); ++rep) if (PH_ON(2 + 14) && IN(pb + 14)) {
            PHASE_BEGIN();
            pg8::Gemm g{WSP(bf16_t, WS_AN), LWP(LW_GU2), S, 2 * DFF, D}; pg8::StaticOrder O; O.init(S, 2 * DFF, G, bx); EpiSwiglu E{WSP(bf16_t, WS_HID)};
            pg8::gemm_phase<EpiSwiglu, pg8::StaticOrder>(lds, g, O, E);
            if (BOTH(pb + 14)) GRID_BAR();
        }
        for (int rep = 0; rep < NREP(15); ++rep) if (PH_ON(2 + 15) && IN(pb + 15)) {
            PHASE_BEGIN();
            pg8::Gemm g{WSP(bf16_t, WS_HID), LWP(LW_DN2), S, D, DFF}; pg8::StaticOrder O; O.init(S, D, G, bx); EpiResid E{WSP(float, WS_H), rep ? 0.f : 0.5f};
            pg8::gemm_phase<EpiResid, pg8::StaticOrder>(lds, g, O, E);
            if (BOTH(pb + 15)) GRID_BAR();
        }
        for (int rep = 0; rep < NREP(16); ++rep) if (PH_ON(2 + 16) && IN(pb + 16)) {
            PHASE_BEGIN();
            if (l + 1 < DEPTH) norm_phase(WSP(float, WS_H), PIN(3) + (size_t)(l + 1) * D, WSP(bf16_t, WS_AN), gw, NGW, lane);
            else { const float* H = WSP(float, WS_H); const float* fg = PIN(27); float* out = (float*)ldptr(PT, 28); for (int m = gw; m < S; m += NGW) norm_row_f32(H + (size_t)m * D, fg, out + (size_t)m * D, lane); }
            if (BOTH(pb + 16)) GRID_BAR();
        }
#undef LWP
    }
#undef IN
#undef BOTH
}
}

extern "C" void kernel_launch(void* const* d_in, const int* in_sizes, int n_in, void* d_out, int out_size, void* d_ws, size_t ws_size, hipStream_t stream) {
    using namespace mk;
    static int grid = 0;
    if (grid == 0) {
        if (n_in != 28 || out_size != S * D || ws_size < WS_END) { fprintf(stderr, "kernel_launch: unexpected n_in %d out %d ws %zu (need %zu)\n", n_in, out_size, ws_size, (size_t)WS_END); grid = -1; return; }
        int dev = 0, cus = 0, per_cu = 0;
        if (hipGetDevice(&dev) != hipSuccess || hipDeviceGetAttribute(&cus, hipDeviceAttributeMultiprocessorCount, dev) != hipSuccess) { grid = -1; return; }
        if (hipFuncSetAttribute((const void*)mega, hipFuncAttributeMaxDynamicSharedMemorySize, LDS_BYTES) != hipSuccess) { fprintf(stderr, "kernel_launch: hipFuncSetAttribute failed\n"); grid = -1; return; }
        if (hipOccupancyMaxActiveBlocksPerMultiprocessor(&per_cu, (const void*)mega, NWAVES * 64, LDS_BYTES) != hipSuccess || per_cu < 1) { fprintf(stderr, "kernel_launch: occupancy query says %d\n", per_cu); }
        (void)hipGetLastError();
        grid = cus;
    }
    if (grid < 0) return;
    (void)hipMemsetAsync((char*)d_ws + WS_CTL, 0, CTL_ZERO_BYTES, stream);
    Args a{};
    for (int i = 0; i < 28; ++i) a.in[i] = d_in[i];
    a.out = (float*)d_out; a.ws = (unsigned char*)d_ws;
#if MK_PER_PHASE
    for (int p = 0; p < N_PHASES; ++p) { a.ph_lo = p; a.ph_hi = p + 1; hipLaunchKernelGGL(mega, dim3(grid), dim3(NWAVES * 64), LDS_BYTES, stream, a); }
#else
    a.ph_lo = 0; a.ph_hi = N_PHASES; hipLaunchKernelGGL(mega, dim3(grid), dim3(NWAVES * 64), LDS_BYTES, stream, a);
#endif
    const hipError_t le = hipPeekAtLastError();
    if (le != hipSuccess) fprintf(stderr, "kernel_launch: launch failed: %s\n", hipGetErrorName(le));
}
```

Before: 11.15 ms.

## Fold RMSNorm into GEMM epilogues via atomic row sum-of-squares and weight-folded gains

Removes the standalone RMSNorm phases (before the input projection, MLA latent norms, cross-attn, FFN2 and next layer) and their grid barriers. The residual epilogues now write an unnormalized bf16 copy and accumulate per-row sum of squares with fixed-point 64-bit atomics. The norm gains are folded into the converted weights, and the consuming GEMM epilogues rescale by the rsqrt. This cuts phases per layer from 17 to 12 and saves the extra full-activation read/write passes, at the cost of atomics, a larger zeroed control region and slightly different rounding from normalizing after the matmul.

```diff
diff --git a/kernel.hip b/kernel.hip
--- a/kernel.hip
+++ b/kernel.hip
@@ -175,29 +175,34 @@
 constexpr int NIN = 12032;
 constexpr float LOG2E = 1.4426950408889634f;
 
+typedef unsigned long long rss_t;
+constexpr float RSS_SCALE = 1048576.f, RSS_INV = 1.f / 1048576.f;
+__device__ __forceinline__ void rss_add(rss_t* p, float ss) { __hip_atomic_fetch_add(p, (rss_t)(ss * RSS_SCALE + 0.5f), __ATOMIC_RELAXED, __HIP_MEMORY_SCOPE_AGENT); }
+__device__ __forceinline__ float rss_rstd(const rss_t* p, float inv_n) { return rsqrtf((float)(*p) * (RSS_INV * inv_n) + 1e-6f); }
 __device__ __forceinline__ float fast_sigmoid(float x) { return __builtin_amdgcn_rcpf(1.f + __builtin_amdgcn_exp2f(-x * LOG2E)); }
 
 
 struct EpiSwiglu {
     static constexpr bool PERM = true, CHAIN = false;
-    bf16_t* HID;
+    bf16_t* HID; const rss_t* rss;
     __device__ __forceinline__ void operator()(f32x4 (&acc)[2][2][4][2], const Unit& u, int wr, int wc, int fr, int fq) const {
         const int row0 = u.pm * 256 + wr * 64 + fr, col = u.pn * 128 + wc * 32 + 8 * fq;
 #pragma unroll
         for (int ai = 0; ai < 2; ++ai)
 #pragma unroll
             for (int m = 0; m < 4; ++m) {
+                const float rs = rss_rstd(rss + row0 + ai * 128 + m * 16, 1.f / D);
                 f32x4 h0, h1;
 #pragma unroll
-                for (int j = 0; j < 4; ++j) { const float g0 = acc[ai][0][m][0][j], g1 = acc[ai][0][m][1][j];
-                    h0[j] = g0 * fast_sigmoid(g0) * acc[ai][1][m][0][j]; h1[j] = g1 * fast_sigmoid(g1) * acc[ai][1][m][1][j]; }
+                for (int j = 0; j < 4; ++j) { const float g0 = acc[ai][0][m][0][j] * rs, g1 = acc[ai][0][m][1][j] * rs;
+                    h0[j] = g0 * fast_sigmoid(g0) * (acc[ai][1][m][0][j] * rs); h1[j] = g1 * fast_sigmoid(g1) * (acc[ai][1][m][1][j] * rs); }
                 *(u32x4*)(HID + (size_t)(row0 + ai * 128 + m * 16) * DFF + col) = pack8(h0, h1);
             }
     }
 };
 struct EpiResid {
     static constexpr bool PERM = true, CHAIN = false;
-    float* H; float alpha;
+    float* H; float alpha; bf16_t* an; rss_t* rss;
     __device__ __forceinline__ void operator()(f32x4 (&acc)[2][2][4][2], const Unit& u, int wr, int wc, int fr, int fq) const {
         const int row0 = u.pm * 256 + wr * 64 + fr, col0 = u.pn * 256 + wc * 32 + 8 * fq;
 #pragma unroll
@@ -210,25 +215,30 @@
 #pragma unroll
                     for (int n = 0; n < 2; ++n) h[m][bj][n] = *(const f32x4*)(rp + bj * 128 + 4 * n); }
 #pragma unroll
-            for (int m = 0; m < 4; ++m) { float* rp = H + (size_t)(row0 + ai * 128 + m * 16) * D + col0;
-#pragma unroll
-                for (int bj = 0; bj < 2; ++bj)
-#pragma unroll
-                    for (int n = 0; n < 2; ++n) *(f32x4*)(rp + bj * 128 + 4 * n) = h[m][bj][n] + acc[ai][bj][m][n] * alpha; }
+            for (int m = 0; m < 4; ++m) { const int row = row0 + ai * 128 + m * 16; float* rp = H + (size_t)row * D + col0; float ss = 0.f;
+#pragma unroll
+                for (int bj = 0; bj < 2; ++bj) {
+#pragma unroll
+                    for (int n = 0; n < 2; ++n) { const f32x4 v = h[m][bj][n] + acc[ai][bj][m][n] * alpha; h[m][bj][n] = v; *(f32x4*)(rp + bj * 128 + 4 * n) = v;
+                        ss += (v[0] * v[0] + v[1] * v[1]) + (v[2] * v[2] + v[3] * v[3]); }
+                    if (an) *(u32x4*)(an + (size_t)row * D + col0 + bj * 128) = pack8(h[m][bj][0], h[m][bj][1]); }
+                if (an) { ss += __shfl_xor(ss, 16); ss += __shfl_xor(ss, 32);
+                    if (fq == 0) rss_add(rss + row, ss); } }
         }
     }
 };
 struct EpiPlain {
     static constexpr bool PERM = true, CHAIN = false;
-    bf16_t* O; int ldc; int npp;
+    bf16_t* O; int ldc; int npp; const rss_t* rss;
     __device__ __forceinline__ void operator()(f32x4 (&acc)[2][2][4][2], const Unit& u, int wr, int wc, int fr, int fq) const {
         const int row0 = u.pm * 256 + wr * 64 + fr, col0 = (u.pn - u.pm * npp) * 256 + wc * 32 + 8 * fq;
 #pragma unroll
         for (int ai = 0; ai < 2; ++ai)
 #pragma unroll
-            for (int m = 0; m < 4; ++m) { bf16_t* rp = O + (size_t)(row0 + ai * 128 + m * 16) * ldc + col0;
-#pragma unroll
-                for (int bj = 0; bj < 2; ++bj) *(u32x4*)(rp + bj * 128) = pack8(acc[ai][bj][m][0], acc[ai][bj][m][1]); }
+            for (int m = 0; m < 4; ++m) { const int row = row0 + ai * 128 + m * 16; bf16_t* rp = O + (size_t)row * ldc + col0;
+                const float rs = rss ? rss_rstd(rss + row, 1.f / D) : 1.f;
+#pragma unroll
+                for (int bj = 0; bj < 2; ++bj) *(u32x4*)(rp + bj * 128) = pack8(acc[ai][bj][m][0] * rs, acc[ai][bj][m][1] * rs); }
     }
 };
 __device__ __forceinline__ void rope8(f32x4& v0, f32x4& v1, const float2* cs) {
@@ -238,7 +248,7 @@
 }
 struct EpiIn {
     static constexpr bool PERM = true, CHAIN = false;
-    bf16_t *QD, *KD, *VD, *CQR, *CKVR, *QG, *KG, *VG, *KM, *GATE; const float2 *cs64, *cs128; const float* bg;
+    bf16_t *QD, *KD, *VD, *CQR, *CKVR, *QG, *KG, *VG, *KM, *GATE; const float2 *cs64, *cs128; const float* bg; const rss_t* rss; rss_t* rssm;
     __device__ __forceinline__ void operator()(f32x4 (&acc)[2][2][4][2], const Unit& u, int wr, int wc, int fr, int fq) const {
         const int pn = u.pn, row0 = u.pm * 256 + wr * 64 + fr, c8 = wc * 32 + 8 * fq;
         int kind, ld, colt; bf16_t* base;
@@ -255,9 +265,10 @@
 #pragma unroll
         for (int ai = 0; ai < 2; ++ai)
 #pragma unroll
-            for (int m = 0; m < 4; ++m) { const int row = row0 + ai * 128 + m * 16;
-#pragma unroll
-                for (int bj = 0; bj < 2; ++bj) { const int col = colt + bj * 128 + c8; f32x4 v0 = acc[ai][bj][m][0], v1 = acc[ai][bj][m][1];
+            for (int m = 0; m < 4; ++m) { const int row = row0 + ai * 128 + m * 16; const float rs = rss_rstd(rss + row, 1.f / D); float ss = 0.f;
+#pragma unroll
+                for (int bj = 0; bj < 2; ++bj) { const int col = colt + bj * 128 + c8; f32x4 v0 = acc[ai][bj][m][0] * rs, v1 = acc[ai][bj][m][1] * rs;
+                    if (kind == 0) ss += (v0[0] * v0[0] + v0[1] * v0[1]) + (v0[2] * v0[2] + v0[3] * v0[3]) + (v1[0] * v1[0] + v1[1] * v1[1]) + (v1[2] * v1[2] + v1[3] * v1[3]);
                     if (kind == 1) rope8(v0, v1, cs64 + (size_t)row * 32 + ((col & 63) >> 3) * 4);
                     else if (kind == 2) rope8(v0, v1, cs128 + (size_t)row * 64 + ((col & 127) >> 3) * 4);
                     else if (kind == 3) { const f32x4 b0 = *(const f32x4*)(bg + col), b1 = *(const f32x4*)(bg + col + 4);
@@ -268,12 +279,14 @@
 #pragma unroll
                             for (int h = 0; h < 8; ++h) *(u32x4*)(KM + (size_t)row * 1536 + h * 192 + 128 + c8) = w; }
                     } else *(u32x4*)(base + (size_t)row * ld + col) = pack8(v0, v1);
-                } }
+                }
+                if (pn >= 12 && pn < 16) { ss += __shfl_xor(ss, 16); ss += __shfl_xor(ss, 32);
+                    if (fq == 0) rss_add(rssm + (pn >= 14 ? S : 0) + row, ss); } }
     }
 };
 struct EpiMlaUp {
     static constexpr bool PERM = true, CHAIN = false;
-    bf16_t *QM, *KM, *VM; const float2* cs64;
+    bf16_t *QM, *KM, *VM; const float2* cs64; const rss_t* rssm;
     __device__ __forceinline__ void operator()(f32x4 (&acc)[2][2][4][2], const Unit& u, int wr, int wc, int fr, int fq) const {
         const int c8 = wc * 32 + 8 * fq;
         if (u.pm < 32) {
@@ -283,7 +296,7 @@
 #pragma unroll
                 for (int ai = 0; ai < 2; ++ai)
 #pragma unroll
-                    for (int m = 0; m < 4; ++m) { const int row = row0 + ai * 128 + m * 16; f32x4 v0 = acc[ai][bj][m][0], v1 = acc[ai][bj][m][1];
+                    for (int m = 0; m < 4; ++m) { const int row = row0 + ai * 128 + m * 16; const float rs = rss_rstd(rssm + row, 1.f / 512.f); f32x4 v0 = acc[ai][bj][m][0] * rs, v1 = acc[ai][bj][m][1] * rs;
                         if (rp) rope8(v0, v1, cs64 + (size_t)row * 32 + a * 4);
                         *(u32x4*)(QM + (size_t)row * 1536 + col) = pack8(v0, v1); } }
         } else {
@@ -291,9 +304,9 @@
 #pragma unroll
             for (int ai = 0; ai < 2; ++ai)
 #pragma unroll
-                for (int m = 0; m < 4; ++m) { const int row = row0 + ai * 128 + m * 16;
-                    *(u32x4*)(KM + (size_t)row * 1536 + h * 192 + c8) = pack8(acc[ai][0][m][0], acc[ai][0][m][1]);
-                    *(u32x4*)(VM + (size_t)row * 1024 + h * 128 + c8) = pack8(acc[ai][1][m][0], acc[ai][1][m][1]); }
+                for (int m = 0; m < 4; ++m) { const int row = row0 + ai * 128 + m * 16; const float rs = rss_rstd(rssm + S + row, 1.f / 512.f);
+                    *(u32x4*)(KM + (size_t)row * 1536 + h * 192 + c8) = pack8(acc[ai][0][m][0] * rs, acc[ai][0][m][1] * rs);
+                    *(u32x4*)(VM + (size_t)row * 1024 + h * 128 + c8) = pack8(acc[ai][1][m][0] * rs, acc[ai][1][m][1] * rs); }
         }
     }
 };
@@ -644,7 +657,7 @@
 #define LAS __attribute__((address_space(3)))
 constexpr size_t MiB = 1u << 20;
 constexpr size_t al256(size_t x) { return (x + 255) & ~(size_t)255; }
-constexpr size_t WS_CTL = 0, CTL_ZERO_BYTES = 1 * MiB;
+constexpr size_t WS_CTL = 0, CTL_ZERO_BYTES = 4 * MiB;
 constexpr size_t WS_CS64 = WS_CTL + CTL_ZERO_BYTES;
 constexpr size_t WS_CS128 = WS_CS64 + (size_t)S * 32 * 8;
 constexpr size_t WS_H = WS_CS128 + (size_t)S * 64 * 8;
@@ -670,6 +683,9 @@
                  LW_ELEMS = LW_DN2 + (size_t)D * DFF;
 constexpr size_t WS_END = WS_LW + 4 * LW_ELEMS * 2;
 constexpr int CW_BAR = 4096;
+constexpr size_t CTL_RSS = 65536;
+constexpr size_t CTL_RSSM = CTL_RSS + (size_t)20 * S * 8;
+static_assert(CTL_RSSM + (size_t)4 * 2 * S * 8 <= CTL_ZERO_BYTES, "CTL map");
 constexpr int RING_BYTES = 131072, MISC_OFF = RING_BYTES + 320, LDS_BYTES = 147456;
 constexpr int NWAVES = 8;
 
@@ -889,7 +905,7 @@
     at::store_o(OX + (size_t)qb * 256 * 512 + h * 128, 512, o, rli);
 }
 
-constexpr int PH_PER_LAYER = 17, N_PHASES = 2 + DEPTH * PH_PER_LAYER;
+constexpr int PH_PER_LAYER = 12, N_PHASES = 2 + DEPTH * PH_PER_LAYER + 1;
 
 __device__ __forceinline__ unsigned char* ldptr(volatile LAS unsigned* PT, int i) {
     const unsigned lo = PT[2 * i], hi = PT[2 * i + 1];
@@ -937,18 +953,18 @@
         for (int rep = 0; rep < (MK_DUP == 100 ? 2 : 1); ++rep)
         for (int l = 0; l < DEPTH; ++l) {
             bf16_t* lw = LW + (size_t)l * LW_ELEMS;
-            cvt_matrix(PIN(4) + (size_t)l * D * 2 * DFF, 2 * DFF, D, 2 * DFF, lw + LW_GU1, 1, nullptr, scr, gw, NGW, lane);
+            cvt_matrix(PIN(4) + (size_t)l * D * 2 * DFF, 2 * DFF, D, 2 * DFF, lw + LW_GU1, 1, PIN(3) + (size_t)l * D, scr, gw, NGW, lane);
             cvt_matrix(PIN(5) + (size_t)l * DFF * D, D, DFF, D, lw + LW_DN1, 0, nullptr, scr, gw, NGW, lane);
-            cvt_matrix(PIN(7) + (size_t)l * D * DIN, DIN, D, 5888, lw + LW_IN, 2, nullptr, scr, gw, NGW, lane);
-            cvt_matrix(PIN(16) + (size_t)l * D * 3 * D, 3 * D, D, 3 * D, lw + LW_IN + (size_t)5888 * D, 0, nullptr, scr, gw, NGW, lane);
-            cvt_matrix(PIN(12) + (size_t)l * 512 * 1536, 1536, 512, 1536, lw + LW_UQKV, 3, nullptr, scr, gw, NGW, lane);
-            cvt_matrix(PIN(13) + (size_t)l * 512 * 2048, 2048, 512, 2048, lw + LW_UQKV + (size_t)1536 * 512, 0, nullptr, scr, gw, NGW, lane);
+            cvt_matrix(PIN(7) + (size_t)l * D * DIN, DIN, D, 5888, lw + LW_IN, 2, PIN(6) + (size_t)l * D, scr, gw, NGW, lane);
+            cvt_matrix(PIN(16) + (size_t)l * D * 3 * D, 3 * D, D, 3 * D, lw + LW_IN + (size_t)5888 * D, 0, PIN(6) + (size_t)l * D, scr, gw, NGW, lane);
+            cvt_matrix(PIN(12) + (size_t)l * 512 * 1536, 1536, 512, 1536, lw + LW_UQKV, 3, PIN(10) + (size_t)l * 512, scr, gw, NGW, lane);
+            cvt_matrix(PIN(13) + (size_t)l * 512 * 2048, 2048, 512, 2048, lw + LW_UQKV + (size_t)1536 * 512, 0, PIN(11) + (size_t)l * 512, scr, gw, NGW, lane);
             for (int n = 0; n < 3; ++n) cvt_matrix(PIN(15) + ((size_t)l * 3 + n) * 1024 * D, D, 1024, D, lw + LW_BR + (size_t)n * D * 1024, 0, nullptr, scr, gw, NGW, lane);
             cvt_matrix(PIN(18) + (size_t)l * D * D, D, D, D, lw + LW_WO, 0, nullptr, scr, gw, NGW, lane);
-            cvt_matrix(PIN(21) + (size_t)l * D * 512, 512, D, 512, lw + LW_XQ, 0, nullptr, scr, gw, NGW, lane);
+            cvt_matrix(PIN(21) + (size_t)l * D * 512, 512, D, 512, lw + LW_XQ, 0, PIN(19) + (size_t)l * D, scr, gw, NGW, lane);
             cvt_matrix(PIN(22) + (size_t)l * D * 1024, 1024, D, 1024, WXKV + (size_t)l * 1024 * D, 0, nullptr, scr, gw, NGW, lane);
             cvt_matrix(PIN(23) + (size_t)l * 512 * D, D, 512, D, lw + LW_XO, 0, nullptr, scr, gw, NGW, lane);
-            cvt_matrix(PIN(25) + (size_t)l * D * 2 * DFF, 2 * DFF, D, 2 * DFF, lw + LW_GU2, 1, nullptr, scr, gw, NGW, lane);
+            cvt_matrix(PIN(25) + (size_t)l * D * 2 * DFF, 2 * DFF, D, 2 * DFF, lw + LW_GU2, 1, PIN(24) + (size_t)l * D, scr, gw, NGW, lane);
             cvt_matrix(PIN(26) + (size_t)l * DFF * D, D, DFF, D, lw + LW_DN2, 0, nullptr, scr, gw, NGW, lane);
             for (int m = gw; m < MEMLEN; m += NGW) norm_row_bf16(PIN(1) + (size_t)m * D, PIN(20) + (size_t)l * D, MEMN + ((size_t)l * MEMLEN + m) * D, lane);
         }
@@ -958,17 +974,18 @@
             const float inv = powf(10000.0f, -((float)(2 * i) / (float)dim)); const float ang = (float)pos[s] * inv;
             const float2 v = make_float2(cosf(ang), sinf(ang));
             if (j < 32) CS64[s * 32 + i] = v; else CS128[s * 64 + i] = v; } }
-        { const float* x = PIN(0); float* H = WSP(float, WS_H); bf16_t* AN = WSP(bf16_t, WS_AN); const float* g0 = PIN(3);
+        { const float* x = PIN(0); float* H = WSP(float, WS_H); bf16_t* AN = WSP(bf16_t, WS_AN); rss_t* RSS0 = (rss_t*)(ws + WS_CTL + CTL_RSS);
           for (int m = gw; m < S; m += NGW) {
-            const f32x4* xr = (const f32x4*)(x + (size_t)m * D) + lane; f32x4* hr = (f32x4*)(H + (size_t)m * D) + lane;
-#pragma unroll
-            for (int j = 0; j < 8; ++j) hr[64 * j] = xr[64 * j];
-            norm_row_bf16(x + (size_t)m * D, g0, AN + (size_t)m * D, lane); } }
+            const f32x4* xr = (const f32x4*)(x + (size_t)m * D) + lane; f32x4* hr = (f32x4*)(H + (size_t)m * D) + lane; unsigned long long* o8 = (unsigned long long*)(AN + (size_t)m * D) + lane; float s = 0.f;
+#pragma unroll
+            for (int j = 0; j < 8; ++j) { const f32x4 v = xr[64 * j]; hr[64 * j] = v; s += (v[0] * v[0] + v[1] * v[1]) + (v[2] * v[2] + v[3] * v[3]);
+                o8[64 * j] = (unsigned long long)pg8::cvt_pk_bf16(v[0], v[1]) | ((unsigned long long)pg8::cvt_pk_bf16(v[2], v[3]) << 32); }
+            s = wave_sum(s); if (lane == 0) RSS0[m] = (rss_t)(s * RSS_SCALE + 0.5f); } }
         if (BOTH(0)) GRID_BAR();
     }
     if (PH_ON(1) && IN(1)) {
         PHASE_BEGIN();
-        pg8::Gemm g{WSP(bf16_t, WS_MEMN), WSP(bf16_t, WS_WXKV), 4 * MEMLEN, 4 * 1024, D}; KvxOrder O{G, bx}; EpiPlain E{WSP(bf16_t, WS_KVX), 1024, 4};
+        pg8::Gemm g{WSP(bf16_t, WS_MEMN), WSP(bf16_t, WS_WXKV), 4 * MEMLEN, 4 * 1024, D}; KvxOrder O{G, bx}; EpiPlain E{WSP(bf16_t, WS_KVX), 1024, 4, nullptr};
         pg8::gemm_phase<EpiPlain, KvxOrder>(lds, g, O, E);
         if (BOTH(1)) GRID_BAR();
     }
@@ -977,35 +994,35 @@
         const float lambda_init = 0.8f - 0.6f * expf(-0.3f * (float)l);
 #define NREP(j) ((MK_DUP == (j) && l == 0) ? 2 : 1)
 #define LWP(off) (WSP(bf16_t, WS_LW) + (size_t)l * LW_ELEMS + (off))
+#define RSSP(k) ((rss_t*)(ws + WS_CTL + CTL_RSS) + (size_t)(4 * l + (k)) * S)
+#define RSSMP() ((rss_t*)(ws + WS_CTL + CTL_RSSM) + (size_t)l * 2 * S)
         for (int rep = 0; rep < NREP(0); ++rep) if (PH_ON(2 + 0) && IN(pb + 0)) {
             PHASE_BEGIN();
-            pg8::Gemm g{WSP(bf16_t, WS_AN), LWP(LW_GU1), S, 2 * DFF, D}; pg8::StaticOrder O; O.init(S, 2 * DFF, G, bx); EpiSwiglu E{WSP(bf16_t, WS_HID)};
+            pg8::Gemm g{WSP(bf16_t, WS_AN), LWP(LW_GU1), S, 2 * DFF, D}; pg8::StaticOrder O; O.init(S, 2 * DFF, G, bx); EpiSwiglu E{WSP(bf16_t, WS_HID), RSSP(0)};
             pg8::gemm_phase<EpiSwiglu, pg8::StaticOrder>(lds, g, O, E);
             if (BOTH(pb + 0)) GRID_BAR();
         }
         for (int rep = 0; rep < NREP(1); ++rep) if (PH_ON(2 + 1) && IN(pb + 1)) {
             PHASE_BEGIN();
-            pg8::Gemm g{WSP(bf16_t, WS_HID), LWP(LW_DN1), S, D, DFF}; pg8::StaticOrder O; O.init(S, D, G, bx); EpiResid E{WSP(float, WS_H), rep ? 0.f : 0.5f};
+            pg8::Gemm g{WSP(bf16_t, WS_HID), LWP(LW_DN1), S, D, DFF}; pg8::StaticOrder O; O.init(S, D, G, bx); EpiResid E{WSP(float, WS_H), rep ? 0.f : 0.5f, rep ? nullptr : WSP(bf16_t, WS_AN), RSSP(1)};
             pg8::gemm_phase<EpiResid, pg8::StaticOrder>(lds, g, O, E);
             if (BOTH(pb + 1)) GRID_BAR();
         }
-        for (int rep = 0; rep < NREP(2); ++rep) if (PH_ON(2 + 2) && IN(pb + 2)) { PHASE_BEGIN(); norm_phase(WSP(float, WS_H), PIN(6) + (size_t)l * D, WSP(bf16_t, WS_AN), gw, NGW, lane); if (BOTH(pb + 2)) GRID_BAR(); }
-        for (int rep = 0; rep < NREP(3); ++rep) if (PH_ON(2 + 3) && IN(pb + 3)) {
+        for (int rep = 0; rep < NREP(2); ++rep) if (PH_ON(2 + 2) && IN(pb + 2)) {
             PHASE_BEGIN();
             pg8::Gemm g{WSP(bf16_t, WS_AN), LWP(LW_IN), S, NIN, D}; pg8::StaticOrder O; O.init(S, NIN, G, bx);
             EpiIn E{WSP(bf16_t, WS_QD), WSP(bf16_t, WS_KD), WSP(bf16_t, WS_VD), WSP(bf16_t, WS_CQR), WSP(bf16_t, WS_CKVR), WSP(bf16_t, WS_QG), WSP(bf16_t, WS_KG), WSP(bf16_t, WS_VG), WSP(bf16_t, WS_KM),
-                    WSP(bf16_t, WS_GATE), WSP(float2, WS_CS64), WSP(float2, WS_CS128), PIN(17) + (size_t)l * 3 * D};
+                    WSP(bf16_t, WS_GATE), WSP(float2, WS_CS64), WSP(float2, WS_CS128), PIN(17) + (size_t)l * 3 * D, RSSP(1), rep ? (rss_t*)(ws + WS_ATMP) : RSSMP()};
             pg8::gemm_phase<EpiIn, pg8::StaticOrder>(lds, g, O, E);
+            if (BOTH(pb + 2)) GRID_BAR();
+        }
+        for (int rep = 0; rep < NREP(3); ++rep) if (PH_ON(2 + 3) && IN(pb + 3)) {
+            PHASE_BEGIN();
+            pg8::Gemm g{WSP(bf16_t, WS_CQR), LWP(LW_UQKV), 2 * S, 1536 + 2048, 512}; MlaOrder O{G, bx}; EpiMlaUp E{WSP(bf16_t, WS_QM), WSP(bf16_t, WS_KM), WSP(bf16_t, WS_VM), WSP(float2, WS_CS64), RSSMP()};
+            pg8::gemm_phase<EpiMlaUp, MlaOrder>(lds, g, O, E);
             if (BOTH(pb + 3)) GRID_BAR();
         }
-        for (int rep = 0; rep < NREP(4); ++rep) if (PH_ON(2 + 4) && IN(pb + 4)) { PHASE_BEGIN(); mla_norm_phase(WSP(bf16_t, WS_CQR), WSP(bf16_t, WS_CKVR), PIN(10) + (size_t)l * 512, PIN(11) + (size_t)l * 512, WSP(bf16_t, WS_ACQ), gw, NGW, lane); if (BOTH(pb + 4)) GRID_BAR(); }
-        for (int rep = 0; rep < NREP(5); ++rep) if (PH_ON(2 + 5) && IN(pb + 5)) {
-            PHASE_BEGIN();
-            pg8::Gemm g{WSP(bf16_t, WS_ACQ), LWP(LW_UQKV), 2 * S, 1536 + 2048, 512}; MlaOrder O{G, bx}; EpiMlaUp E{WSP(bf16_t, WS_QM), WSP(bf16_t, WS_KM), WSP(bf16_t, WS_VM), WSP(float2, WS_CS64)};
-            pg8::gemm_phase<EpiMlaUp, MlaOrder>(lds, g, O, E);
-            if (BOTH(pb + 5)) GRID_BAR();
-        }
-        for (int rep = 0; rep < NREP(6); ++rep) if (PH_ON(2 + 6) && IN(pb + 6)) {
+        for (int rep = 0; rep < NREP(4); ++rep) if (PH_ON(2 + 4) && IN(pb + 4)) {
             { PHASE_BEGIN();
               const float* lp = PIN(8) + (size_t)l * 256;
               const float lam = expf(wave_sum(lp[lane] * lp[64 + lane])) - expf(wave_sum(lp[128 + lane] * lp[192 + lane])) + lambda_init;
@@ -1015,59 +1032,58 @@
             { PHASE_BEGIN();
               for (int r2 = 0; r2 < NREP(62); ++r2) for (int L = bx; L < 256; L += G) gqa_unit(WSP(bf16_t, WS_QG), WSP(bf16_t, WS_KG), WSP(bf16_t, WS_VG), WSP(bf16_t, WS_OB) + (size_t)2 * S * 1024, PIN(14) + (size_t)l * 8, L & 7, L >> 3, (char*)lds_raw); }
             __syncthreads();
-            if (BOTH(pb + 6)) GRID_BAR();
-        }
-        for (int rep = 0; rep < NREP(7); ++rep) if (PH_ON(2 + 7) && IN(pb + 7)) {
+            if (BOTH(pb + 4)) GRID_BAR();
+        }
+        for (int rep = 0; rep < NREP(5); ++rep) if (PH_ON(2 + 5) && IN(pb + 5)) {
             PHASE_BEGIN();
             pg8::Gemm g{WSP(bf16_t, WS_OB), LWP(LW_BR), 3 * S, 3 * D, 1024}; BranchOrder O; O.so.init(S, D, G, bx); EpiBranch E{WSP(bf16_t, WS_GATE), WSP(bf16_t, WS_MG)};
             pg8::gemm_phase<EpiBranch, BranchOrder>(lds, g, O, E);
+            if (BOTH(pb + 5)) GRID_BAR();
+        }
+        for (int rep = 0; rep < NREP(6); ++rep) if (PH_ON(2 + 6) && IN(pb + 6)) {
+            PHASE_BEGIN();
+            pg8::Gemm g{WSP(bf16_t, WS_MG), LWP(LW_WO), S, D, D}; pg8::StaticOrder O; O.init(S, D, G, bx); EpiResid E{WSP(float, WS_H), rep ? 0.f : 1.f, rep ? nullptr : WSP(bf16_t, WS_AN), RSSP(2)};
+            pg8::gemm_phase<EpiResid, pg8::StaticOrder>(lds, g, O, E);
+            if (BOTH(pb + 6)) GRID_BAR();
+        }
+        for (int rep = 0; rep < NREP(7); ++rep) if (PH_ON(2 + 7) && IN(pb + 7)) {
+            PHASE_BEGIN();
+            pg8::Gemm g{WSP(bf16_t, WS_AN), LWP(LW_XQ), S, 512, D}; pg8::StaticOrder O; O.init(S, 512, G, bx); EpiPlain E{WSP(bf16_t, WS_QX), 512, 0, RSSP(2)};
+            pg8::gemm_phase<EpiPlain, pg8::StaticOrder>(lds, g, O, E);
             if (BOTH(pb + 7)) GRID_BAR();
         }
         for (int rep = 0; rep < NREP(8); ++rep) if (PH_ON(2 + 8) && IN(pb + 8)) {
-            PHASE_BEGIN();
-            pg8::Gemm g{WSP(bf16_t, WS_MG), LWP(LW_WO), S, D, D}; pg8::StaticOrder O; O.init(S, D, G, bx); EpiResid E{WSP(float, WS_H), rep ? 0.f : 1.f};
-            pg8::gemm_phase<EpiResid, pg8::StaticOrder>(lds, g, O, E);
-            if (BOTH(pb + 8)) GRID_BAR();
-        }
-        for (int rep = 0; rep < NREP(9); ++rep) if (PH_ON(2 + 9) && IN(pb + 9)) { PHASE_BEGIN(); norm_phase(WSP(float, WS_H), PIN(19) + (size_t)l * D, WSP(bf16_t, WS_AN), gw, NGW, lane); if (BOTH(pb + 9)) GRID_BAR(); }
-        for (int rep = 0; rep < NREP(10); ++rep) if (PH_ON(2 + 10) && IN(pb + 10)) {
-            PHASE_BEGIN();
-            pg8::Gemm g{WSP(bf16_t, WS_AN), LWP(LW_XQ), S, 512, D}; pg8::StaticOrder O; O.init(S, 512, G, bx); EpiPlain E{WSP(bf16_t, WS_QX), 512, 0};
-            pg8::gemm_phase<EpiPlain, pg8::StaticOrder>(lds, g, O, E);
-            if (BOTH(pb + 10)) GRID_BAR();
-        }
-        for (int rep = 0; rep < NREP(11); ++rep) if (PH_ON(2 + 11) && IN(pb + 11)) {
             PHASE_BEGIN();
             for (int L = bx; L < 128; L += G) xattn_unit(WSP(bf16_t, WS_QX), WSP(bf16_t, WS_KVX) + (size_t)l * MEMLEN * 1024, WSP(bf16_t, WS_OX), L & 3, L >> 2, (char*)lds_raw);
             __syncthreads();
+            if (BOTH(pb + 8)) GRID_BAR();
+        }
+        for (int rep = 0; rep < NREP(9); ++rep) if (PH_ON(2 + 9) && IN(pb + 9)) {
+            PHASE_BEGIN();
+            pg8::Gemm g{WSP(bf16_t, WS_OX), LWP(LW_XO), S, D, 512}; pg8::StaticOrder O; O.init(S, D, G, bx); EpiResid E{WSP(float, WS_H), rep ? 0.f : 1.f, rep ? nullptr : WSP(bf16_t, WS_AN), RSSP(3)};
+            pg8::gemm_phase<EpiResid, pg8::StaticOrder>(lds, g, O, E);
+            if (BOTH(pb + 9)) GRID_BAR();
+        }
+        for (int rep = 0; rep < NREP(10); ++rep) if (PH_ON(2 + 10) && IN(pb + 10)) {
+            PHASE_BEGIN();
+            pg8::Gemm g{WSP(bf16_t, WS_AN), LWP(LW_GU2), S, 2 * DFF, D}; pg8::StaticOrder O; O.init(S, 2 * DFF, G, bx); EpiSwiglu E{WSP(bf16_t, WS_HID), RSSP(3)};
+            pg8::gemm_phase<EpiSwiglu, pg8::StaticOrder>(lds, g, O, E);
+            if (BOTH(pb + 10)) GRID_BAR();
+        }
+        for (int rep = 0; rep < NREP(11); ++rep) if (PH_ON(2 + 11) && IN(pb + 11)) {
+            PHASE_BEGIN();
+            pg8::Gemm g{WSP(bf16_t, WS_HID), LWP(LW_DN2), S, D, DFF}; pg8::StaticOrder O; O.init(S, D, G, bx); EpiResid E{WSP(float, WS_H), rep ? 0.f : 0.5f, rep ? nullptr : WSP(bf16_t, WS_AN), RSSP(4)};
+            pg8::gemm_phase<EpiResid, pg8::StaticOrder>(lds, g, O, E);
             if (BOTH(pb + 11)) GRID_BAR();
         }
-        for (int rep = 0; rep < NREP(12); ++rep) if (PH_ON(2 + 12) && IN(pb + 12)) {
-            PHASE_BEGIN();
-            pg8::Gemm g{WSP(bf16_t, WS_OX), LWP(LW_XO), S, D, 512}; pg8::StaticOrder O; O.init(S, D, G, bx); EpiResid E{WSP(float, WS_H), rep ? 0.f : 1.f};
-            pg8::gemm_phase<EpiResid, pg8::StaticOrder>(lds, g, O, E);
-            if (BOTH(pb + 12)) GRID_BAR();
-        }
-        for (int rep = 0; rep < NREP(13); ++rep) if (PH_ON(2 + 13) && IN(pb + 13)) { PHASE_BEGIN(); norm_phase(WSP(float, WS_H), PIN(24) + (size_t)l * D, WSP(bf16_t, WS_AN), gw, NGW, lane); if (BOTH(pb + 13)) GRID_BAR(); }
-        for (int rep = 0; rep < NREP(14); ++rep) if (PH_ON(2 + 14) && IN(pb + 14)) {
-            PHASE_BEGIN();
-            pg8::Gemm g{WSP(bf16_t, WS_AN), LWP(LW_GU2), S, 2 * DFF, D}; pg8::StaticOrder O; O.init(S, 2 * DFF, G, bx); EpiSwiglu E{WSP(bf16_t, WS_HID)};
-            pg8::gemm_phase<EpiSwiglu, pg8::StaticOrder>(lds, g, O, E);
-            if (BOTH(pb + 14)) GRID_BAR();
-        }
-        for (int rep = 0; rep < NREP(15); ++rep) if (PH_ON(2 + 15) && IN(pb + 15)) {
-            PHASE_BEGIN();
-            pg8::Gemm g{WSP(bf16_t, WS_HID), LWP(LW_DN2), S, D, DFF}; pg8::StaticOrder O; O.init(S, D, G, bx); EpiResid E{WSP(float, WS_H), rep ? 0.f : 0.5f};
-            pg8::gemm_phase<EpiResid, pg8::StaticOrder>(lds, g, O, E);
-            if (BOTH(pb + 15)) GRID_BAR();
-        }
-        for (int rep = 0; rep < NREP(16); ++rep) if (PH_ON(2 + 16) && IN(pb + 16)) {
-            PHASE_BEGIN();
-            if (l + 1 < DEPTH) norm_phase(WSP(float, WS_H), PIN(3) + (size_t)(l + 1) * D, WSP(bf16_t, WS_AN), gw, NGW, lane);
-            else { const float* H = WSP(float, WS_H); const float* fg = PIN(27); float* out = (float*)ldptr(PT, 28); for (int m = gw; m < S; m += NGW) norm_row_f32(H + (size_t)m * D, fg, out + (size_t)m * D, lane); }
-            if (BOTH(pb + 16)) GRID_BAR();
-        }
 #undef LWP
+#undef RSSP
+#undef RSSMP
+    }
+    if (PH_ON(14) && IN(2 + DEPTH * PH_PER_LAYER)) {
+        PHASE_BEGIN();
+        const float* H = WSP(float, WS_H); const float* fg = PIN(27); float* out = (float*)ldptr(PT, 28);
+        for (int m = gw; m < S; m += NGW) norm_row_f32(H + (size_t)m * D, fg, out + (size_t)m * D, lane);
     }
 #undef IN
 #undef BOTH
```

Result: no change. 11.15 ms (-0.0%).
